# Kernel optimization log

Hardware: AMD Instinct MI355X
Metric: run time of the kernel (lower is better)

## Reference

```python
"""Two-layer interleaved hybrid decoder trunk (causal).

Layer i uses token mixer (i mod 2): 0 -> chunked causal gMLP spatial gating,
1 -> sliding-window (128) grouped-query attention with learned per-head sinks
and partial rotary. Each layer is a macaron block:
  x += 1/2 * SwiGLU(RMSNorm(x))
  x += TokenMixer(RMSNorm(x))
  x += 1/2 * SwiGLU(RMSNorm(x))
  x += sigmoid(RMSNorm(x) @ W_gate) * (p[i] @ W_proj)      (per-layer embedding)
followed at the end by one final RMSNorm.

Inputs: x (BATCH, SEQ, D_MODEL) float32, p (DEPTH, BATCH, SEQ, 256) float32,
plus all weights. Output: (BATCH, SEQ, D_MODEL).
"""
import jax, jax.numpy as jnp
from jax import lax

D_MODEL = 2048
BATCH = 4
SEQ = 4096
DEPTH = 2

N_MIXERS = 2
N_GMLP_LAYERS = (DEPTH + 1) // 2
N_SWA_LAYERS = DEPTH // 2
D_FF = 5632
FFN_RESIDUAL_WEIGHT = 0.5
PLE_DIM = 256
RMS_EPS = 1e-6
LN_EPS = 1e-5
CHUNK = 128
GMLP_WIDTH = 2 * D_MODEL
GMLP_GROUPS = 16
GMLP_GROUP_DIM = GMLP_WIDTH // GMLP_GROUPS
N_Q_HEADS = 32
N_KV_HEADS = 4
HEAD_DIM = 64
Q_PER_KV = N_Q_HEADS // N_KV_HEADS
WINDOW = 128
ROPE_THETA = 500000.0
ROPE_DIM = HEAD_DIM // 4


def rms_norm(x, g):
    xf = x.astype(jnp.float32)
    y = xf * lax.rsqrt(jnp.mean(xf * xf, axis=-1, keepdims=True) + RMS_EPS)
    return (y * g.astype(jnp.float32)).astype(x.dtype)


def layer_norm(x, g, b):
    xf = x.astype(jnp.float32)
    mu = jnp.mean(xf, axis=-1, keepdims=True)
    var = jnp.mean(jnp.square(xf - mu), axis=-1, keepdims=True)
    y = (xf - mu) * lax.rsqrt(var + LN_EPS)
    return (y * g.astype(jnp.float32) + b.astype(jnp.float32)).astype(x.dtype)


def swiglu(h, w1, w3, w2):
    return (jax.nn.silu(h @ w1) * (h @ w3)) @ w2


def gmlp_chunk_mixer(h, w_in, ln_g, ln_b, w_s, b_s, w_out):
    """Causal chunked spatial gating: out = W_out (u * (W_s v + b)).
    w_s: (G, CHUNK, CHUNK) per channel group, lower-triangular incl. diagonal."""
    B, S, _ = h.shape
    z = jax.nn.gelu(h @ w_in, approximate=False)
    u, v = jnp.split(z, 2, axis=-1)
    v = layer_norm(v, ln_g, ln_b)
    v = v.reshape(B, S // CHUNK, CHUNK, GMLP_GROUPS, GMLP_GROUP_DIM)
    causal = jnp.tril(jnp.ones((CHUNK, CHUNK), dtype=bool))
    w = jnp.where(causal[None], w_s, jnp.zeros((), w_s.dtype))
    s = jnp.einsum('gts,bcsgd->bctgd', w, v) + b_s.T[:, :, None]
    gated = u * s.reshape(B, S, GMLP_WIDTH)
    return gated @ w_out


def rope_tables(S):
    inv_freq = ROPE_THETA ** (-jnp.arange(0, ROPE_DIM, 2, dtype=jnp.float32) / ROPE_DIM)
    ang = jnp.arange(S, dtype=jnp.float32)[:, None] * inv_freq[None, :]
    return jnp.cos(ang), jnp.sin(ang)


def apply_partial_rope(x, cos, sin):
    """x: (B,S,H,HEAD_DIM); rotate first ROPE_DIM dims (half-split pairs)."""
    half = ROPE_DIM // 2
    c = cos[:, None, :].astype(x.dtype)
    s = sin[:, None, :].astype(x.dtype)
    x1 = x[..., :half]
    x2 = x[..., half:ROPE_DIM]
    return jnp.concatenate([x1 * c - x2 * s, x2 * c + x1 * s, x[..., ROPE_DIM:]], axis=-1)


def swa_sink_attention(h, wq, bq, wk, bk, wv, bv, sinks, wo, bo):
    """Causal sliding-window GQA (window WINDOW incl. self) with per-head sink logits,
    evaluated on banded blocks: each 128-query block sees its own and the previous key block."""
    B, S, _ = h.shape
    NB = S // WINDOW
    q = (h @ wq + bq).reshape(B, S, N_Q_HEADS, HEAD_DIM)
    k = (h @ wk + bk).reshape(B, S, N_KV_HEADS, HEAD_DIM)
    v = (h @ wv + bv).reshape(B, S, N_KV_HEADS, HEAD_DIM)
    cos, sin = rope_tables(S)
    q = apply_partial_rope(q, cos, sin)
    k = apply_partial_rope(k, cos, sin)
    q = q.reshape(B, NB, WINDOW, N_KV_HEADS, Q_PER_KV, HEAD_DIM)
    k = k.reshape(B, NB, WINDOW, N_KV_HEADS, HEAD_DIM)
    v = v.reshape(B, NB, WINDOW, N_KV_HEADS, HEAD_DIM)
    pad = ((0, 0), (1, 0), (0, 0), (0, 0), (0, 0))
    kb = jnp.concatenate([jnp.pad(k, pad)[:, :-1], k], axis=2)
    vb = jnp.concatenate([jnp.pad(v, pad)[:, :-1], v], axis=2)
    scores = jnp.einsum('bnqkgd,bnskd->bnkgqs', q, kb).astype(jnp.float32) * (HEAD_DIM ** -0.5)
    qpos = jnp.arange(WINDOW)[:, None] + WINDOW
    kpos = jnp.arange(2 * WINDOW)[None, :]
    diff = qpos - kpos
    band = (diff >= 0) & (diff < WINDOW)
    has_prev = (jnp.arange(NB) > 0)[:, None, None]
    valid = jnp.where(has_prev, band[None], (band & (kpos >= WINDOW))[None])
    scores = jnp.where(valid[None, :, None, None], scores, -jnp.inf)
    sink = sinks.astype(jnp.float32).reshape(N_KV_HEADS, Q_PER_KV)[None, None, :, :, None, None]
    m = jnp.maximum(jnp.max(scores, axis=-1, keepdims=True), sink)
    e = jnp.exp(scores - m)
    denom = jnp.sum(e, axis=-1, keepdims=True) + jnp.exp(sink - m)
    probs = (e / denom).astype(vb.dtype)
    o = jnp.einsum('bnkgqs,bnskd->bnqkgd', probs, vb).reshape(B, S, N_Q_HEADS * HEAD_DIM)
    return o @ wo + bo


def per_layer_embedding(x, p_i, g, w_gate, w_proj):
    gate = jax.nn.sigmoid(rms_norm(x, g) @ w_gate)
    return gate * (p_i @ w_proj)


def setup_inputs(seed: int = 0) -> dict:
    key = jax.random.key(seed)
    ks = iter(jax.random.split(key, 40))
    f32 = jnp.float32

    def dense(shape, scale=1.0):
        return jax.random.normal(next(ks), shape, f32) * (scale * shape[-2] ** -0.5)

    def gain(shape):
        return 1.0 + 0.02 * jax.random.normal(next(ks), shape, f32)

    def bias(shape, s=0.02):
        return s * jax.random.normal(next(ks), shape, f32)

    out_scale = (2.0 * DEPTH) ** -0.5
    NA, NBL = N_GMLP_LAYERS, N_SWA_LAYERS
    QW = N_Q_HEADS * HEAD_DIM
    KW = N_KV_HEADS * HEAD_DIM
    return {
        "x": jax.random.normal(next(ks), (BATCH, SEQ, D_MODEL), f32),
        "p": jax.random.normal(next(ks), (DEPTH, BATCH, SEQ, PLE_DIM), f32),
        "ffn1_norm": gain((DEPTH, D_MODEL)),
        "ffn1_w1": dense((DEPTH, D_MODEL, D_FF)),
        "ffn1_w3": dense((DEPTH, D_MODEL, D_FF)),
        "ffn1_w2": dense((DEPTH, D_FF, D_MODEL), out_scale),
        "mix_norm": gain((DEPTH, D_MODEL)),
        "ffn2_norm": gain((DEPTH, D_MODEL)),
        "ffn2_w1": dense((DEPTH, D_MODEL, D_FF)),
        "ffn2_w3": dense((DEPTH, D_MODEL, D_FF)),
        "ffn2_w2": dense((DEPTH, D_FF, D_MODEL), out_scale),
        "ple_norm": gain((DEPTH, D_MODEL)),
        "ple_w_gate": dense((DEPTH, D_MODEL, D_MODEL)),
        "ple_w_proj": dense((DEPTH, PLE_DIM, D_MODEL), out_scale),
        "gmlp_w_in": dense((NA, D_MODEL, 2 * GMLP_WIDTH)),
        "gmlp_ln_g": gain((NA, GMLP_WIDTH)),
        "gmlp_ln_b": bias((NA, GMLP_WIDTH)),
        "gmlp_w_s": dense((NA, GMLP_GROUPS, CHUNK, CHUNK), 0.5),
        "gmlp_b_s": 1.0 + bias((NA, GMLP_GROUPS, CHUNK)),
        "gmlp_w_out": dense((NA, GMLP_WIDTH, D_MODEL), out_scale),
        "swa_wq": dense((NBL, D_MODEL, QW)),
        "swa_bq": bias((NBL, QW)),
        "swa_wk": dense((NBL, D_MODEL, KW)),
        "swa_bk": bias((NBL, KW)),
        "swa_wv": dense((NBL, D_MODEL, KW)),
        "swa_bv": bias((NBL, KW)),
        "swa_sinks": 0.5 * jax.random.normal(next(ks), (NBL, N_Q_HEADS), f32),
        "swa_wo": dense((NBL, QW, D_MODEL), out_scale),
        "swa_bo": bias((NBL, D_MODEL)),
        "final_norm": gain((D_MODEL,)),
    }


def reference(x, p, ffn1_norm, ffn1_w1, ffn1_w3, ffn1_w2, mix_norm,
              ffn2_norm, ffn2_w1, ffn2_w3, ffn2_w2,
              ple_norm, ple_w_gate, ple_w_proj,
              gmlp_w_in, gmlp_ln_g, gmlp_ln_b, gmlp_w_s, gmlp_b_s, gmlp_w_out,
              swa_wq, swa_bq, swa_wk, swa_bk, swa_wv, swa_bv, swa_sinks, swa_wo, swa_bo,
              final_norm):
    for i in range(DEPTH):
        x = x + FFN_RESIDUAL_WEIGHT * swiglu(rms_norm(x, ffn1_norm[i]), ffn1_w1[i], ffn1_w3[i], ffn1_w2[i])
        h = rms_norm(x, mix_norm[i])
        j = i // N_MIXERS
        if i % N_MIXERS == 0:
            x = x + gmlp_chunk_mixer(h, gmlp_w_in[j], gmlp_ln_g[j], gmlp_ln_b[j],
                                     gmlp_w_s[j], gmlp_b_s[j], gmlp_w_out[j])
        else:
            x = x + swa_sink_attention(h, swa_wq[j], swa_bq[j], swa_wk[j], swa_bk[j],
                                       swa_wv[j], swa_bv[j], swa_sinks[j], swa_wo[j], swa_bo[j])
        x = x + FFN_RESIDUAL_WEIGHT * swiglu(rms_norm(x, ffn2_norm[i]), ffn2_w1[i], ffn2_w3[i], ffn2_w2[i])
        x = x + per_layer_embedding(x, p[i], ple_norm[i], ple_w_gate[i], ple_w_proj[i])
    return rms_norm(x, final_norm)
```

## Files before the change

### kernel.hip

```cpp
#include <hip/hip_runtime.h>
#include <cstdio>
#include <cstdint>
#include <cmath>
namespace pg8 {
#define PG8_LAS __attribute__((address_space(3)))
typedef unsigned short bf16_t;
typedef short bf16x8 __attribute__((ext_vector_type(8)));
typedef float f32x4 __attribute__((ext_vector_type(4)));
typedef unsigned u32x4 __attribute__((ext_vector_type(4)));
constexpr int BM = 256, BK = 64, HALF = 128, HTB = HALF * BK * 2  , STAGE_BYTES = 8 * HTB, NXCD = 8, WGM = 8;

__host__ __device__ __forceinline__ int lds_byte(int r, int c) { const int st = (r >> 4) * 2 + (c >> 5), rr = r & 15, cc = c & 31, ob = rr * 64 + cc * 2; return st * 1024 + (ob ^ (((ob >> 9) & 1) << 5)); }
__host__ __device__ __forceinline__ void stage_rc(int b, int& R, int& C) { const int st = b / 1024, sb = b % 1024, swz = sb ^ (((sb >> 9) & 1) << 5); R = (st >> 1) * 16 + swz / 64; C = (st & 1) * 32 + (swz % 64) / 2; }
__host__ __device__ __forceinline__ int perm32(int rho) { const int n = rho >> 4, i = rho & 15; return 8 * (i >> 2) + 4 * n + (i & 3); }

struct Unit { int pm, pn; };
struct Gemm { const bf16_t* A; const bf16_t* Bt; int M, N, K, lda; };

struct StaticOrder {
    int nM, nN, nwg, G, c;
    __host__ __device__ void init(int M, int N, int G_, int c_) { nM = M / BM; nN = N / BM; nwg = nM * nN; G = G_; c = c_; }
    __host__ __device__ bool next(int i, Unit& u) const {
        const long L = (long)i * G + c; if (L >= nwg) return false;
        int wgid = (int)L; { const int q = nwg / NXCD, r = nwg % NXCD, xcd = wgid % NXCD, off = wgid / NXCD; wgid = (xcd < r ? xcd * (q + 1) : r * (q + 1) + (xcd - r) * q) + off; }
        const int nig = WGM * nN, gid = wgid / nig, fm = gid * WGM, gsz = (nM - fm) < WGM ? (nM - fm) : WGM;
        u.pm = fm + ((wgid % nig) % gsz); u.pn = (wgid % nig) / gsz; return true;
    }
    __device__ __forceinline__ void a_ready(const Unit&) const {}
    __device__ __forceinline__ void done(const Unit&) const {}
};

__device__ __forceinline__ unsigned cvt_pk_bf16(float lo, float hi) { unsigned r; asm volatile("v_cvt_pk_bf16_f32 %0, %1, %2" : "=v"(r) : "v"(lo), "v"(hi)); return r; }
typedef float f32x2 __attribute__((ext_vector_type(2)));
__device__ __forceinline__ f32x2 gelu_pk(f32x2 v) {
    const f32x2 av = __builtin_elementwise_abs(v), d = av * 0.2316418882f + 1.0f;
    f32x2 t; t.x = __builtin_amdgcn_rcpf(d.x); t.y = __builtin_amdgcn_rcpf(d.y);
    f32x2 q = t * 0.5307027145f + (-0.7265760135f); q = q * t + 0.7107068705f; q = q * t + (-0.142248368f); q = q * t + 0.127414796f; q = q * t;
    const f32x2 s = (v * v) * (-0.72134752044f);
    f32x2 e; e.x = __builtin_amdgcn_exp2f(s.x); e.y = __builtin_amdgcn_exp2f(s.y);
    const f32x2 m = v * (q * e), r = v - m;
    f32x2 o; o.x = v.x < 0.f ? m.x : r.x; o.y = v.y < 0.f ? m.y : r.y; return o;
}
constexpr int XD = 2048;
typedef unsigned u32x2 __attribute__((ext_vector_type(2)));
__device__ __forceinline__ float row_rstd(const float* ssqp, int row, int fq) {
    const f32x4* p = (const f32x4*)(ssqp + (size_t)row * 32 + fq * 8);
    const f32x4 a = p[0], b = p[1];
    float s = ((a[0] + a[1]) + (a[2] + a[3])) + ((b[0] + b[1]) + (b[2] + b[3]));
    s += __shfl_xor(s, 16); s += __shfl_xor(s, 32);
    return __builtin_amdgcn_rsqf(s * (1.0f / 2048.0f) + 1e-6f);
}
__device__ __forceinline__ float sigmoid_f(float z) { return __builtin_amdgcn_rcpf(1.0f + __builtin_amdgcn_exp2f(z * -1.4426950408889634f)); }
__device__ __forceinline__ u32x4 pack8(const f32x4& v0, const f32x4& v1) { u32x4 w; w.x = cvt_pk_bf16(v0[0], v0[1]); w.y = cvt_pk_bf16(v0[2], v0[3]); w.z = cvt_pk_bf16(v1[0], v1[1]); w.w = cvt_pk_bf16(v1[2], v1[3]); return w; }
__device__ __forceinline__ float bf_lo(unsigned w) { return __uint_as_float(w << 16); }
__device__ __forceinline__ float bf_hi(unsigned w) { return __uint_as_float(w & 0xffff0000u); }

struct EpiSwiGLU {
    static constexpr bool PERM = true, AFTER_DRAIN = false;
    bf16_t* H; int ldh; const float* ssqp;
    __device__ __forceinline__ void operator()(const f32x4 (&acc)[2][2][4][2], const Unit& u, int wr, int wc, int fr, int fq) const {
        const int row0 = u.pm * BM + wr * 64 + fr, col0 = u.pn * HALF + wc * 32 + 8 * fq;
#pragma unroll
        for (int ai = 0; ai < 2; ++ai)
#pragma unroll
            for (int m = 0; m < 4; ++m) { const int row = row0 + ai * HALF + m * 16; const float rs = row_rstd(ssqp, row, fq);
                f32x4 h[2];
#pragma unroll
                for (int n = 0; n < 2; ++n) { const f32x4 a = acc[ai][0][m][n] * rs, b = acc[ai][1][m][n] * rs;
#pragma unroll
                    for (int e = 0; e < 4; ++e) h[n][e] = a[e] * b[e] * sigmoid_f(a[e]); }
                *(u32x4*)(H + (size_t)row * ldh + col0) = pack8(h[0], h[1]); }
    }
};
struct EpiResid {
    static constexpr bool PERM = true, AFTER_DRAIN = false;
    const float* xin; float* xout; bf16_t* xb; float* ssq_out; const float* bias; float alpha;
    __device__ __forceinline__ void operator()(const f32x4 (&acc)[2][2][4][2], const Unit& u, int wr, int wc, int fr, int fq) const {
        const int row0 = u.pm * BM + wr * 64 + fr, col0 = u.pn * BM + wc * 32 + 8 * fq;
        f32x4 bv[2][2];
#pragma unroll
        for (int bj = 0; bj < 2; ++bj)
#pragma unroll
            for (int n = 0; n < 2; ++n) bv[bj][n] = bias ? *(const f32x4*)(bias + col0 + bj * HALF + 4 * n) : (f32x4){0.f, 0.f, 0.f, 0.f};
#pragma unroll
        for (int ai = 0; ai < 2; ++ai)
#pragma unroll
            for (int m = 0; m < 4; ++m) { const int row = row0 + ai * HALF + m * 16; const size_t off = (size_t)row * XD + col0; float ss = 0.f;
#pragma unroll
                for (int bj = 0; bj < 2; ++bj) {
                    const f32x4 x0 = *(const f32x4*)(xin + off + bj * HALF), x1 = *(const f32x4*)(xin + off + bj * HALF + 4);
                    const f32x4 v0 = x0 + acc[ai][bj][m][0] * alpha + bv[bj][0], v1 = x1 + acc[ai][bj][m][1] * alpha + bv[bj][1];
                    *(f32x4*)(xout + off + bj * HALF) = v0; *(f32x4*)(xout + off + bj * HALF + 4) = v1;
                    *(u32x4*)(xb + off + bj * HALF) = pack8(v0, v1);
                    ss += (v0[0] * v0[0] + v0[1] * v0[1]) + (v0[2] * v0[2] + v0[3] * v0[3]) + (v1[0] * v1[0] + v1[1] * v1[1]) + (v1[2] * v1[2] + v1[3] * v1[3]); }
                ss += __shfl_xor(ss, 16); ss += __shfl_xor(ss, 32);
                if (fq == 0) ssq_out[(size_t)row * 32 + u.pn * 4 + wc] = ss;
                if (m & 1) asm volatile("" ::: "memory"); }
    }
};
struct EpiGelu {
    static constexpr bool PERM = true, AFTER_DRAIN = false;
    bf16_t* Z; int ldz; const float* ssqp; float* vstat;
    __device__ __forceinline__ void operator()(const f32x4 (&acc)[2][2][4][2], const Unit& u, int wr, int wc, int fr, int fq) const {
        const int row0 = u.pm * BM + wr * 64 + fr, col0 = u.pn * BM + wc * 32 + 8 * fq;
#pragma unroll
        for (int ai = 0; ai < 2; ++ai)
#pragma unroll
            for (int m = 0; m < 4; ++m) { const int row = row0 + ai * HALF + m * 16; const float rs = row_rstd(ssqp, row, fq); float s1 = 0.f, s2 = 0.f;
#pragma unroll
                for (int bj = 0; bj < 2; ++bj) { f32x4 v0 = acc[ai][bj][m][0] * rs, v1 = acc[ai][bj][m][1] * rs;
                    const f32x2 a = gelu_pk((f32x2){v0[0], v0[1]}), b = gelu_pk((f32x2){v0[2], v0[3]}), c = gelu_pk((f32x2){v1[0], v1[1]}), d = gelu_pk((f32x2){v1[2], v1[3]});
                    v0 = (f32x4){a.x, a.y, b.x, b.y}; v1 = (f32x4){c.x, c.y, d.x, d.y};
                    *(u32x4*)(Z + (size_t)row * ldz + col0 + bj * HALF) = pack8(v0, v1);
                    s1 += ((v0[0] + v0[1]) + (v0[2] + v0[3])) + ((v1[0] + v1[1]) + (v1[2] + v1[3]));
                    s2 += (v0[0] * v0[0] + v0[1] * v0[1]) + (v0[2] * v0[2] + v0[3] * v0[3]) + (v1[0] * v1[0] + v1[1] * v1[1]) + (v1[2] * v1[2] + v1[3] * v1[3]); }
                if (u.pn >= 16) { s1 += __shfl_xor(s1, 16); s1 += __shfl_xor(s1, 32); s2 += __shfl_xor(s2, 16); s2 += __shfl_xor(s2, 32);
                    if (fq == 0) *(f32x2*)(vstat + ((size_t)row * 64 + (u.pn - 16) * 4 + wc) * 2) = (f32x2){s1, s2}; } }
    }
};
struct EpiQKV {
    static constexpr bool PERM = true, AFTER_DRAIN = false;
    bf16_t* O; int ldo; const float* ssqp; const float* bq; const float* bk; const float* bv;
    __device__ __forceinline__ void operator()(const f32x4 (&acc)[2][2][4][2], const Unit& u, int wr, int wc, int fr, int fq) const {
        const int row0 = u.pm * BM + wr * 64 + fr, cin = wc * 32 + 8 * fq, col0 = u.pn * BM + cin;
        const float* bp = bq ? (u.pn < 8 ? bq + u.pn * BM : (u.pn == 8 ? bk : bv)) + cin : nullptr;
        f32x4 bvv[2][2];
#pragma unroll
        for (int bj = 0; bj < 2; ++bj)
#pragma unroll
            for (int n = 0; n < 2; ++n) bvv[bj][n] = bp ? *(const f32x4*)(bp + bj * HALF + 4 * n) : (f32x4){0.f, 0.f, 0.f, 0.f};
#pragma unroll
        for (int ai = 0; ai < 2; ++ai)
#pragma unroll
            for (int m = 0; m < 4; ++m) { const int row = row0 + ai * HALF + m * 16; const float rs = ssqp ? row_rstd(ssqp, row, fq) : 1.0f;
#pragma unroll
                for (int bj = 0; bj < 2; ++bj) *(u32x4*)(O + (size_t)row * ldo + col0 + bj * HALF) = pack8(acc[ai][bj][m][0] * rs + bvv[bj][0], acc[ai][bj][m][1] * rs + bvv[bj][1]); }
    }
};
struct EpiPLE {
    static constexpr bool PERM = true, AFTER_DRAIN = false;
    float* x; bf16_t* xb; float* ssq_out; const float* ssqp; const bf16_t* pj;
    __device__ __forceinline__ void operator()(const f32x4 (&acc)[2][2][4][2], const Unit& u, int wr, int wc, int fr, int fq) const {
        const int row0 = u.pm * BM + wr * 64 + fr, col0 = u.pn * BM + wc * 32 + 8 * fq;
#pragma unroll
        for (int ai = 0; ai < 2; ++ai)
#pragma unroll
            for (int m = 0; m < 4; ++m) { const int row = row0 + ai * HALF + m * 16; const size_t off = (size_t)row * XD + col0; const float rs = row_rstd(ssqp, row, fq); float ss = 0.f;
#pragma unroll
                for (int bj = 0; bj < 2; ++bj) {
                    const f32x4 x0 = *(const f32x4*)(x + off + bj * HALF), x1 = *(const f32x4*)(x + off + bj * HALF + 4);
                    const u32x4 pw = *(const u32x4*)(pj + off + bj * HALF);
                    const f32x4 p0 = (f32x4){bf_lo(pw.x), bf_hi(pw.x), bf_lo(pw.y), bf_hi(pw.y)}, p1 = (f32x4){bf_lo(pw.z), bf_hi(pw.z), bf_lo(pw.w), bf_hi(pw.w)};
                    f32x4 v0, v1;
#pragma unroll
                    for (int e = 0; e < 4; ++e) { v0[e] = x0[e] + sigmoid_f(acc[ai][bj][m][0][e] * rs) * p0[e]; v1[e] = x1[e] + sigmoid_f(acc[ai][bj][m][1][e] * rs) * p1[e]; }
                    *(f32x4*)(x + off + bj * HALF) = v0; *(f32x4*)(x + off + bj * HALF + 4) = v1;
                    *(u32x4*)(xb + off + bj * HALF) = pack8(v0, v1);
                    ss += (v0[0] * v0[0] + v0[1] * v0[1]) + (v0[2] * v0[2] + v0[3] * v0[3]) + (v1[0] * v1[0] + v1[1] * v1[1]) + (v1[2] * v1[2] + v1[3] * v1[3]); }
                ss += __shfl_xor(ss, 16); ss += __shfl_xor(ss, 32);
                if (fq == 0) ssq_out[(size_t)row * 32 + u.pn * 4 + wc] = ss;
                if (m & 1) asm volatile("" ::: "memory"); }
    }
};

template <class Epi, class Sched, bool ALIGN_EPI = false, bool SP2 = false>
__device__ __forceinline__ void gemm_phase(PG8_LAS unsigned char* lds, const Gemm g, const Sched& S, const Epi& E) {
    const int tid = threadIdx.x, wid = __builtin_amdgcn_readfirstlane(tid >> 6), lane = tid & 63, wr = wid >> 2, wc = wid & 3, fr = lane & 15, fq = lane >> 4;
    const int K = g.K, nt = K / BK;
    unsigned voffA[2], voffB[2];
#pragma unroll
    for (int i = 0; i < 2; ++i) { int R, C; stage_rc(tid * 16 + i * 8192, R, C); const int Rb = Epi::PERM ? ((R & ~31) + perm32(R & 31)) : R;
        voffA[i] = (unsigned)(R * g.lda + C) * 2u; voffB[i] = (unsigned)(Rb * K + C) * 2u; }
    const size_t kstep = (size_t)(BK * 2);
    const size_t hstepA = (size_t)HALF * g.lda * 2, hstepB = (size_t)HALF * K * 2;
    const size_t tstepA = 2 * hstepA, tstepB = 2 * hstepB;
    const unsigned ldsw = (unsigned)wid * 1024u;
    const int aoff = lds_byte(wr * 64 + fr, fq * 8), boff = lds_byte(wc * 32 + fr, fq * 8);
#define PG8_SA(b, h) (((b) * 2 + (h)) * HTB)
#define PG8_SB(b, h) ((4 + (b) * 2 + (h)) * HTB)
#define PG8_STAGE(bufoff, gbase, voff) do { _Pragma("unroll") for (int _i = 0; _i < 2; ++_i) \
        __builtin_amdgcn_global_load_lds((const unsigned*)((const char*)(gbase) + (voff)[_i]), (PG8_LAS unsigned*)(lds + (bufoff) + ldsw + _i * 8192), 16, 0, 0); } while (0)
#define PG8_LDA(dst, b, h) do { _Pragma("unroll") for (int m = 0; m < 4; ++m) _Pragma("unroll") for (int k = 0; k < 2; ++k) dst[m][k] = *(const PG8_LAS bf16x8*)(lds + PG8_SA(b, h) + aoff + m * 2048 + k * 1024); } while (0)
#define PG8_LDB(dst, b, h) do { _Pragma("unroll") for (int n = 0; n < 2; ++n) _Pragma("unroll") for (int k = 0; k < 2; ++k) dst[n][k] = *(const PG8_LAS bf16x8*)(lds + PG8_SB(b, h) + boff + n * 2048 + k * 1024); } while (0)
#define PG8_MMA(ai, bj, At, Bt) do { __builtin_amdgcn_s_setprio(1); _Pragma("unroll") for (int m = 0; m < 4; ++m) _Pragma("unroll") for (int n = 0; n < 2; ++n) _Pragma("unroll") for (int k = 0; k < 2; ++k) \
        acc[ai][bj][m][n] = __builtin_amdgcn_mfma_f32_16x16x32_bf16(Bt[n][k], At[m][k], acc[ai][bj][m][n], 0, 0, 0); __builtin_amdgcn_s_setprio(0); } while (0)
#define PG8_WAIT_V(n) asm volatile("s_waitcnt vmcnt(" #n ")" ::: "memory")
#define PG8_WAIT_L(n) asm volatile("s_waitcnt lgkmcnt(" #n ")" ::: "memory")
#define PG8_BAR __builtin_amdgcn_s_barrier()
#define PG8_SCHED __builtin_amdgcn_sched_barrier(0)
    Unit cur, nxt; int ui = 0;
    if (!S.next(0, cur)) return;
    f32x4 acc[2][2][4][2];
#pragma unroll
    for (int a = 0; a < 2; ++a)
#pragma unroll
        for (int b = 0; b < 2; ++b)
#pragma unroll
            for (int m = 0; m < 4; ++m)
#pragma unroll
                for (int n = 0; n < 2; ++n) acc[a][b][m][n] = (f32x4){0.f, 0.f, 0.f, 0.f};
    bf16x8 At[4][2], B0[2][2], B1[2][2];
    const char* cA = (const char*)g.A + (size_t)cur.pm * tstepA; const char* cB = (const char*)g.Bt + (size_t)cur.pn * tstepB;
    S.a_ready(cur);
    if constexpr (SP2) {
        PG8_STAGE(PG8_SB(0, 0), cB, voffB); PG8_STAGE(PG8_SB(0, 1), cB + hstepB, voffB); PG8_STAGE(PG8_SA(0, 0), cA, voffA); PG8_STAGE(PG8_SA(0, 1), cA + hstepA, voffA);
        if (wr == 1) PG8_BAR;
        PG8_WAIT_V(2); PG8_BAR;
        PG8_STAGE(PG8_SB(1, 0), cB + kstep, voffB); PG8_STAGE(PG8_SA(1, 0), cA + kstep, voffA); PG8_STAGE(PG8_SB(1, 1), cB + hstepB + kstep, voffB);
        PG8_WAIT_V(6); PG8_BAR;
    } else {
        PG8_STAGE(PG8_SB(0, 0), cB, voffB); PG8_STAGE(PG8_SA(0, 0), cA, voffA); PG8_STAGE(PG8_SB(0, 1), cB + hstepB, voffB); PG8_STAGE(PG8_SA(0, 1), cA + hstepA, voffA);
        if (wr == 1) PG8_BAR;
        PG8_WAIT_V(4); PG8_BAR;
        PG8_STAGE(PG8_SB(1, 0), cB + kstep, voffB); PG8_STAGE(PG8_SA(1, 0), cA + kstep, voffA); PG8_STAGE(PG8_SB(1, 1), cB + hstepB + kstep, voffB);
        PG8_WAIT_V(6); PG8_BAR;
    }
    for (;;) {
        const bool has_next = S.next(ui + 1, nxt);
        const char* nA = has_next ? (const char*)g.A + (size_t)nxt.pm * tstepA : cA; const char* nB = has_next ? (const char*)g.Bt + (size_t)nxt.pn * tstepB : cB;
        for (int t = 0; t < nt; t += 2) {
            const bool last = (t == nt - 2);
            const char* a1 = cA + (size_t)(t + 1) * kstep;
            const char* a2 = last ? nA : cA + (size_t)(t + 2) * kstep; const char* b2 = last ? nB : cB + (size_t)(t + 2) * kstep;
            const char* a3 = a2 + kstep; const char* b3 = b2 + kstep;
            if (last && has_next) S.a_ready(nxt);
            if constexpr (SP2) {
            PG8_LDB(B0, 0, 0); PG8_LDB(B1, 0, 1); PG8_SCHED; PG8_LDA(At, 0, 0); PG8_STAGE(PG8_SA(1, 1), a1 + hstepA, voffA);
            PG8_WAIT_V(8); PG8_WAIT_L(0); PG8_BAR; PG8_MMA(0, 0, At, B0); PG8_MMA(0, 1, At, B1); PG8_BAR; PG8_SCHED;
            PG8_LDA(At, 0, 1); PG8_STAGE(PG8_SB(0, 0), b2, voffB); PG8_STAGE(PG8_SB(0, 1), b2 + hstepB, voffB); PG8_STAGE(PG8_SA(0, 0), a2, voffA);
            PG8_WAIT_V(8); PG8_WAIT_L(0); PG8_BAR; PG8_MMA(1, 0, At, B0); PG8_MMA(1, 1, At, B1); PG8_BAR; PG8_SCHED;
            PG8_LDB(B0, 1, 0); PG8_LDB(B1, 1, 1); PG8_SCHED; PG8_LDA(At, 1, 0); PG8_STAGE(PG8_SA(0, 1), a2 + hstepA, voffA);
            PG8_WAIT_V(8); PG8_WAIT_L(0); PG8_BAR; PG8_MMA(0, 0, At, B0); PG8_MMA(0, 1, At, B1); PG8_BAR; PG8_SCHED;
            PG8_LDA(At, 1, 1); PG8_STAGE(PG8_SB(1, 0), b3, voffB); PG8_STAGE(PG8_SB(1, 1), b3 + hstepB, voffB); PG8_STAGE(PG8_SA(1, 0), a3, voffA);
            PG8_WAIT_V(8); PG8_WAIT_L(0); PG8_BAR; PG8_MMA(1, 0, At, B0); PG8_MMA(1, 1, At, B1); PG8_BAR; PG8_SCHED;
            } else {
            PG8_LDB(B0, 0, 0); PG8_SCHED; PG8_LDA(At, 0, 0); PG8_STAGE(PG8_SA(1, 1), a1 + hstepA, voffA);
            PG8_WAIT_L(8); PG8_BAR; PG8_WAIT_L(0); PG8_MMA(0, 0, At, B0); PG8_BAR; PG8_SCHED;
            PG8_LDB(B1, 0, 1); PG8_STAGE(PG8_SB(0, 0), b2, voffB);
            PG8_BAR; PG8_WAIT_L(0); PG8_MMA(0, 1, At, B1); PG8_BAR;
            PG8_LDA(At, 0, 1); PG8_STAGE(PG8_SA(0, 0), a2, voffA);
            PG8_BAR; PG8_WAIT_L(0); PG8_MMA(1, 0, At, B0); PG8_BAR; PG8_SCHED;
            PG8_STAGE(PG8_SB(0, 1), b2 + hstepB, voffB);
            PG8_WAIT_V(6); PG8_BAR; PG8_MMA(1, 1, At, B1); PG8_BAR;
            PG8_LDB(B0, 1, 0); PG8_SCHED; PG8_LDA(At, 1, 0); PG8_STAGE(PG8_SA(0, 1), a2 + hstepA, voffA);
            PG8_WAIT_L(8); PG8_BAR; PG8_WAIT_L(0); PG8_MMA(0, 0, At, B0); PG8_BAR; PG8_SCHED;
            PG8_LDB(B1, 1, 1); PG8_STAGE(PG8_SB(1, 0), b3, voffB);
            PG8_BAR; PG8_WAIT_L(0); PG8_MMA(0, 1, At, B1); PG8_BAR;
            PG8_LDA(At, 1, 1); PG8_STAGE(PG8_SA(1, 0), a3, voffA);
            PG8_BAR; PG8_WAIT_L(0); PG8_MMA(1, 0, At, B0); PG8_BAR; PG8_SCHED;
            PG8_STAGE(PG8_SB(1, 1), b3 + hstepB, voffB);
            PG8_WAIT_V(6); PG8_BAR; PG8_MMA(1, 1, At, B1); PG8_BAR;
            }
        }
        if constexpr (ALIGN_EPI) { if (wr == 0) PG8_BAR; }
        if constexpr (!Epi::AFTER_DRAIN) { E(acc, cur, wr, wc, fr, fq); S.done(cur); }
        if (!has_next) break;
#pragma unroll
        for (int a = 0; a < 2; ++a)
#pragma unroll
            for (int b = 0; b < 2; ++b)
#pragma unroll
                for (int m = 0; m < 4; ++m)
#pragma unroll
                    for (int n = 0; n < 2; ++n) acc[a][b][m][n] = (f32x4){0.f, 0.f, 0.f, 0.f};
        cur = nxt; cA = nA; cB = nB; ++ui;
        if constexpr (ALIGN_EPI) { if (wr == 1) PG8_BAR; }
    }
    PG8_WAIT_V(0);
    if constexpr (!ALIGN_EPI) { if (wr == 0) PG8_BAR; }
    PG8_BAR;
    if constexpr (Epi::AFTER_DRAIN) { E.fused(acc, cur, wr, wc, fr, fq, lds, wid, lane); S.done(cur); }
#undef PG8_SA
#undef PG8_SB
#undef PG8_STAGE
#undef PG8_LDA
#undef PG8_LDB
#undef PG8_MMA
#undef PG8_WAIT_V
#undef PG8_WAIT_L
#undef PG8_BAR
#undef PG8_SCHED
}
}
#include <hip/hip_cooperative_groups.h>
namespace cg = cooperative_groups;
#ifndef MK_MULTI
#define MK_MULTI 1
#endif
#define LAS __attribute__((address_space(3)))
typedef unsigned short bf16;
typedef float f32x4 __attribute__((ext_vector_type(4)));
typedef float f32x2 __attribute__((ext_vector_type(2)));
typedef unsigned u32x4 __attribute__((ext_vector_type(4)));
typedef unsigned u32x2 __attribute__((ext_vector_type(2)));
typedef short bf16x8 __attribute__((ext_vector_type(8)));
typedef short s16x4 __attribute__((ext_vector_type(4)));

constexpr int BATCH = 4, SEQ = 4096, M = BATCH * SEQ, D = 2048, FF = 5632, PLE = 256, GW = 4096, NQH = 32, NKV = 4, HD = 64, QKVW = 2560;
constexpr int NPHASE = 18;
constexpr size_t MiB = 1u << 20;
constexpr size_t WS_ROPE = 1 * MiB, WS_SS0 = 2 * MiB, WS_SS1 = 4 * MiB, WS_VSTAT = 6 * MiB, WS_PB = 16 * MiB, WS_XB0 = 32 * MiB, WS_XB1 = 96 * MiB, WS_PJ = 160 * MiB, WS_BIG = 224 * MiB;
constexpr size_t WS_W13 = 480 * MiB, SZ_W13 = (size_t)2 * FF * D * 2;
constexpr size_t WS_W2 = WS_W13 + 4 * SZ_W13, SZ_W2 = (size_t)D * FF * 2;
constexpr size_t WS_WG = WS_W2 + 4 * SZ_W2, SZ_WG = (size_t)D * D * 2;
constexpr size_t WS_WP = WS_WG + 2 * SZ_WG, SZ_WP = (size_t)D * PLE * 2;
constexpr size_t WS_WIN = WS_WP + 2 * SZ_WP, WS_WOUT = WS_WIN + (size_t)2 * GW * D * 2, WS_WQKV = WS_WOUT + (size_t)D * GW * 2, WS_WO = WS_WQKV + (size_t)QKVW * D * 2, WS_END = WS_WO + (size_t)D * D * 2;
constexpr int LDS_BYTES = 135168;

__device__ __forceinline__ unsigned f2bf(float f) { unsigned u = __builtin_bit_cast(unsigned, f); return (u + 0x7fffu + ((u >> 16) & 1u)) >> 16; }
__device__ __forceinline__ unsigned pk2(float lo, float hi) { return f2bf(lo) | (f2bf(hi) << 16); }
__device__ __forceinline__ float bflo(unsigned w) { return __uint_as_float(w << 16); }
__device__ __forceinline__ float bfhi(unsigned w) { return __uint_as_float(w & 0xffff0000u); }
__device__ __forceinline__ float wave_sum(float v) {
#pragma unroll
    for (int o = 1; o < 64; o <<= 1) v += __shfl_xor(v, o);
    return v;
}
#define LDS_WAIT() asm volatile("s_waitcnt lgkmcnt(0)" ::: "memory")

struct Args { const float* in[30]; float* out; unsigned char* ws; float invf[8]; int lo, hi; };

__device__ __forceinline__ void transpose_item(const float* W, int K, int N, bf16* WT, const float* gain, int mode, int row_off, LAS float* scr, int item, int lane) {
    const int nblk = N / 32, kb = item / nblk, nb = item % nblk, k0 = 64 * kb, n0 = 32 * nb;
#pragma unroll 8
    for (int i = 0; i < 32; ++i) { const int kk = 2 * i + (lane >> 5); float v = W[(size_t)(k0 + kk) * N + n0 + (lane & 31)]; if (gain) v *= gain[k0 + kk]; scr[kk * 33 + (lane & 31)] = v; }
    LDS_WAIT(); asm volatile("" ::: "memory");
    const int c = lane & 7;
#pragma unroll
    for (int j = 0; j < 4; ++j) { const int n = (lane >> 3) + 8 * j; const LAS float* s = scr + (8 * c) * 33 + n;
        u32x4 o; o.x = pk2(s[0 * 33], s[1 * 33]); o.y = pk2(s[2 * 33], s[3 * 33]); o.z = pk2(s[4 * 33], s[5 * 33]); o.w = pk2(s[6 * 33], s[7 * 33]);
        const int ng = n0 + n, drow = mode ? (((ng >> 7) << 8) + (ng & 127) + row_off) : (row_off + ng);
        *(u32x4*)(WT + (size_t)drow * K + k0 + 8 * c) = o; }
    LDS_WAIT(); asm volatile("" ::: "memory");
}
__device__ __forceinline__ void p0_prologue(const Args& a, LAS unsigned char* lds) {
    const int tid = threadIdx.x, lane = tid & 63, wave = tid >> 6, G = gridDim.x;
    LAS float* scr = (LAS float*)(lds + wave * 16384);
    const int gw = blockIdx.x * 8 + wave, NGW = G * 8;
    unsigned char* ws = a.ws;
    constexpr int I_UP = (D / 64) * (FF / 32), I_DN = (FF / 64) * (D / 32), I_DD = (D / 64) * (D / 32), I_PJ = (PLE / 64) * (D / 32), I_IN = (D / 64) * (2 * GW / 32), I_OUT = (GW / 64) * (D / 32), I_KV = (D / 64) * (256 / 32);
    constexpr int I_LAYER = 4 * I_UP + 2 * I_DN + I_DD + I_PJ;
    constexpr int NITEMS = 2 * I_LAYER + I_IN + I_OUT + 2 * I_DD + 2 * I_KV;
    for (int it = gw; it < NITEMS; it += NGW) {
        int r = it; const float* src = nullptr; int K = 0, N = 0; bf16* dst = nullptr; const float* gain = nullptr; int mode = 0, off = 0; bool hit = false;
#define JOB(CNT, SRC, KK, NN, DST, GAIN, MODE, OFF) if (!hit) { if (r < (CNT)) { src = (SRC); K = (KK); N = (NN); dst = (bf16*)(DST); gain = (GAIN); mode = (MODE); off = (OFF); hit = true; } else r -= (CNT); }
        if (r < 2 * I_LAYER) { const int l = r / I_LAYER; r -= l * I_LAYER;
            JOB(I_UP, a.in[3] + (size_t)l * D * FF, D, FF, ws + WS_W13 + (size_t)(0 * 2 + l) * SZ_W13, a.in[2] + l * D, 1, 0)
            JOB(I_UP, a.in[4] + (size_t)l * D * FF, D, FF, ws + WS_W13 + (size_t)(0 * 2 + l) * SZ_W13, a.in[2] + l * D, 1, 128)
            JOB(I_DN, a.in[5] + (size_t)l * D * FF, FF, D, ws + WS_W2 + (size_t)(0 * 2 + l) * SZ_W2, nullptr, 0, 0)
            JOB(I_UP, a.in[8] + (size_t)l * D * FF, D, FF, ws + WS_W13 + (size_t)(1 * 2 + l) * SZ_W13, a.in[7] + l * D, 1, 0)
            JOB(I_UP, a.in[9] + (size_t)l * D * FF, D, FF, ws + WS_W13 + (size_t)(1 * 2 + l) * SZ_W13, a.in[7] + l * D, 1, 128)
            JOB(I_DN, a.in[10] + (size_t)l * D * FF, FF, D, ws + WS_W2 + (size_t)(1 * 2 + l) * SZ_W2, nullptr, 0, 0)
            JOB(I_DD, a.in[12] + (size_t)l * D * D, D, D, ws + WS_WG + (size_t)l * SZ_WG, a.in[11] + l * D, 0, 0)
            JOB(I_PJ, a.in[13] + (size_t)l * PLE * D, PLE, D, ws + WS_WP + (size_t)l * SZ_WP, nullptr, 0, 0)
        } else { r -= 2 * I_LAYER;
            JOB(I_IN, a.in[14], D, 2 * GW, ws + WS_WIN, a.in[6], 0, 0)
            JOB(I_OUT, a.in[19], GW, D, ws + WS_WOUT, nullptr, 0, 0)
            JOB(I_DD, a.in[20], D, D, ws + WS_WQKV, a.in[6] + D, 0, 0)
            JOB(I_KV, a.in[22], D, 256, ws + WS_WQKV, a.in[6] + D, 0, 2048)
            JOB(I_KV, a.in[24], D, 256, ws + WS_WQKV, a.in[6] + D, 0, 2304)
            JOB(I_DD, a.in[27], D, D, ws + WS_WO, nullptr, 0, 0)
        }
#undef JOB
        if (hit) transpose_item(src, K, N, dst, gain, mode, off, scr, r, lane);
    }
    { const float* x = a.in[0]; bf16* xb = (bf16*)(ws + WS_XB0); float* ss0 = (float*)(ws + WS_SS0);
      for (int m = gw; m < M; m += NGW) { const f32x4* xr = (const f32x4*)(x + (size_t)m * D) + lane; u32x2* o8 = (u32x2*)(xb + (size_t)m * D) + lane; float s = 0.f;
#pragma unroll
          for (int j = 0; j < 8; ++j) { const f32x4 v = xr[64 * j]; s += (v[0] * v[0] + v[1] * v[1]) + (v[2] * v[2] + v[3] * v[3]); u32x2 w; w.x = pk2(v[0], v[1]); w.y = pk2(v[2], v[3]); o8[64 * j] = w; }
          s = wave_sum(s); if (lane < 32) ss0[(size_t)m * 32 + lane] = lane == 0 ? s : 0.f; } }
    { const float* p = a.in[1]; bf16* pb = (bf16*)(ws + WS_PB); const size_t n8 = (size_t)2 * M * PLE / 8;
      for (size_t i = (size_t)blockIdx.x * 512 + tid; i < n8; i += (size_t)G * 512) { const f32x4 v0 = *(const f32x4*)(p + i * 8), v1 = *(const f32x4*)(p + i * 8 + 4);
          u32x4 w; w.x = pk2(v0[0], v0[1]); w.y = pk2(v0[2], v0[3]); w.z = pk2(v1[0], v1[1]); w.w = pk2(v1[2], v1[3]); *(u32x4*)(pb + i * 8) = w; } }
    { f32x2* rt = (f32x2*)(ws + WS_ROPE);
      for (int i = blockIdx.x * 512 + tid; i < SEQ * 8; i += G * 512) { const int pos = i >> 3, j = i & 7;
          const float ang = __fmul_rn((float)pos, a.invf[j]); const double rev = (double)ang * 0.15915494309189535; const float fr = (float)(rev - __builtin_rint(rev));
          rt[i] = (f32x2){__builtin_amdgcn_cosf(fr), __builtin_amdgcn_sinf(fr)}; } }
}

__device__ __forceinline__ s16x4 tr_read(const LAS bf16* p) { return __builtin_bit_cast(s16x4, __builtin_amdgcn_ds_read_tr16_b64_v4i16((LAS s16x4*)p)); }

__device__ __forceinline__ void spatial_phase(LAS unsigned char* lds, bf16* Z, const float* vstat, const float* lng, const float* lnb, const float* wsp, const float* bsp) {
    const int tid = threadIdx.x, lane = tid & 63, wid = tid >> 6, fr = lane & 15, fq = lane >> 4, q4 = (lane & 15) >> 2, p4 = lane & 3;
    constexpr int WP = 136, VP = 272;
    LAS bf16* Wl = (LAS bf16*)lds;
    LAS bf16* Vl = (LAS bf16*)(lds + 128 * WP * 2);
    LAS float* MU = (LAS float*)(lds + 128 * WP * 2 + 128 * VP * 2);
    LAS float* RS = MU + 128;
    const int th = wid >> 2, cq = wid & 3;
    for (int idx = blockIdx.x; idx < (M / 128) * 16; idx += gridDim.x) {
        const int chunk = idx >> 4, g = idx & 15; const size_t rowb = (size_t)chunk * 128;
        { const int row = tid >> 2, qq = tid & 3; const f32x4* sp = (const f32x4*)(vstat + ((rowb + row) * 64 + qq * 16) * 2); float s1 = 0.f, s2 = 0.f;
#pragma unroll
          for (int j = 0; j < 8; ++j) { const f32x4 v = sp[j]; s1 += v[0] + v[2]; s2 += v[1] + v[3]; }
          s1 += __shfl_xor(s1, 1); s1 += __shfl_xor(s1, 2); s2 += __shfl_xor(s2, 1); s2 += __shfl_xor(s2, 2);
          const float mean = s1 * (1.0f / GW), var = fmaxf(s2 * (1.0f / GW) - mean * mean, 0.f);
          if (qq == 0) { MU[row] = mean; RS[row] = __builtin_amdgcn_rsqf(var + 1e-5f); } }
        { const float* wg = wsp + (size_t)g * 128 * 128;
#pragma unroll
          for (int j = 0; j < 8; ++j) { const int e = tid + 512 * j, t = e >> 5, s4 = (e & 31) * 4; f32x4 v = *(const f32x4*)(wg + t * 128 + s4);
#pragma unroll
              for (int k = 0; k < 4; ++k) if (s4 + k > t) v[k] = 0.f;
              u32x2 w; w.x = pk2(v[0], v[1]); w.y = pk2(v[2], v[3]); *(LAS u32x2*)(Wl + t * WP + s4) = w; } }
        __syncthreads();
        { const int c8 = (tid & 31) * 8; const int ch = g * 256 + c8;
          const f32x4 g0 = *(const f32x4*)(lng + ch), g1 = *(const f32x4*)(lng + ch + 4), b0 = *(const f32x4*)(lnb + ch), b1 = *(const f32x4*)(lnb + ch + 4);
#pragma unroll
          for (int j = 0; j < 8; ++j) { const int s = (tid >> 5) + 16 * j; const u32x4 w = *(const u32x4*)(Z + (rowb + s) * (2 * GW) + GW + ch); const float mu = MU[s], rs = RS[s];
              f32x4 v0 = (f32x4){bflo(w.x), bfhi(w.x), bflo(w.y), bfhi(w.y)}, v1 = (f32x4){bflo(w.z), bfhi(w.z), bflo(w.w), bfhi(w.w)};
              v0 = (v0 - mu) * rs * g0 + b0; v1 = (v1 - mu) * rs * g1 + b1;
              u32x4 o; o.x = pk2(v0[0], v0[1]); o.y = pk2(v0[2], v0[3]); o.z = pk2(v1[0], v1[1]); o.w = pk2(v1[2], v1[3]); *(LAS u32x4*)(Vl + s * VP + c8) = o; } }
        __syncthreads();
        f32x4 acc[4][4];
#pragma unroll
        for (int i = 0; i < 4; ++i)
#pragma unroll
            for (int j = 0; j < 4; ++j) acc[i][j] = (f32x4){0.f, 0.f, 0.f, 0.f};
#pragma unroll
        for (int ks = 0; ks < 4; ++ks) {
            bf16x8 wf[4], vf[4];
#pragma unroll
            for (int tt = 0; tt < 4; ++tt) wf[tt] = *(const LAS bf16x8*)(Wl + (th * 64 + tt * 16 + fr) * WP + ks * 32 + fq * 8);
#pragma unroll
            for (int ct = 0; ct < 4; ++ct) { const LAS bf16* vp = Vl + (ks * 32 + 8 * fq + q4) * VP + cq * 64 + ct * 16 + 4 * p4;
                const s16x4 lo = tr_read(vp), hi = tr_read(vp + 4 * VP); vf[ct] = (bf16x8){lo[0], lo[1], lo[2], lo[3], hi[0], hi[1], hi[2], hi[3]}; }
#pragma unroll
            for (int ct = 0; ct < 4; ++ct)
#pragma unroll
                for (int tt = 0; tt < 4; ++tt) acc[ct][tt] = __builtin_amdgcn_mfma_f32_16x16x32_bf16(vf[ct], wf[tt], acc[ct][tt], 0, 0, 0);
        }
#pragma unroll
        for (int tt = 0; tt < 4; ++tt) { const int t = th * 64 + tt * 16 + fr; const float bsv = bsp[g * 128 + t];
#pragma unroll
            for (int ct = 0; ct < 4; ++ct) { bf16* up = Z + (rowb + t) * (2 * GW) + g * 256 + cq * 64 + ct * 16 + 4 * fq; const u32x2 w = *(const u32x2*)up;
                u32x2 o; o.x = pk2(bflo(w.x) * (acc[ct][tt][0] + bsv), bfhi(w.x) * (acc[ct][tt][1] + bsv)); o.y = pk2(bflo(w.y) * (acc[ct][tt][2] + bsv), bfhi(w.y) * (acc[ct][tt][3] + bsv)); *(u32x2*)up = o; } }
        __syncthreads();
    }
}

__device__ __forceinline__ void attn_phase(LAS unsigned char* lds, const bf16* QKV, bf16* O, const float* rope, const float* sinks) {
    const int tid = threadIdx.x, lane = tid & 63, wid = tid >> 6, fr = lane & 15, fq = lane >> 4, q4 = (lane & 15) >> 2, p4 = lane & 3;
    constexpr int KP = 72;
    LAS bf16* Kl = (LAS bf16*)lds;
    LAS bf16* Vl = (LAS bf16*)(lds + 272 * KP * 2);
    const int NB = SEQ / 128;
    for (int idx = blockIdx.x; idx < BATCH * NB * NKV; idx += gridDim.x) {
        const int kh = idx & 3, nb = (idx >> 2) % NB, b = idx / (4 * NB);
        { const int r = tid >> 1, half = tid & 1; const int pos = (nb - 1) * 128 + r;
          u32x4 kw[4], vw[4];
          if (pos >= 0) { const bf16* kp = QKV + ((size_t)b * SEQ + pos) * QKVW + 2048 + kh * 64 + half * 32;
#pragma unroll
              for (int c = 0; c < 4; ++c) { kw[c] = *(const u32x4*)(kp + 8 * c); vw[c] = *(const u32x4*)(kp + 256 + 8 * c); }
              if (half == 0) { const f32x4* rp = (const f32x4*)(rope + (size_t)pos * 16);
                  const f32x4 r0 = rp[0], r1 = rp[1], r2 = rp[2], r3 = rp[3];
                  const float cs[8] = {r0[0], r0[2], r1[0], r1[2], r2[0], r2[2], r3[0], r3[2]}, sn[8] = {r0[1], r0[3], r1[1], r1[3], r2[1], r2[3], r3[1], r3[3]};
                  float x1[8], x2[8];
#pragma unroll
                  for (int e = 0; e < 4; ++e) { x1[2 * e] = bflo(kw[0][e]); x1[2 * e + 1] = bfhi(kw[0][e]); x2[2 * e] = bflo(kw[1][e]); x2[2 * e + 1] = bfhi(kw[1][e]); }
#pragma unroll
                  for (int e = 0; e < 4; ++e) { kw[0][e] = pk2(x1[2 * e] * cs[2 * e] - x2[2 * e] * sn[2 * e], x1[2 * e + 1] * cs[2 * e + 1] - x2[2 * e + 1] * sn[2 * e + 1]);
                                                kw[1][e] = pk2(x2[2 * e] * cs[2 * e] + x1[2 * e] * sn[2 * e], x2[2 * e + 1] * cs[2 * e + 1] + x1[2 * e + 1] * sn[2 * e + 1]); } }
          } else {
#pragma unroll
              for (int c = 0; c < 4; ++c) { kw[c] = (u32x4){0u, 0u, 0u, 0u}; vw[c] = (u32x4){0u, 0u, 0u, 0u}; } }
#pragma unroll
          for (int c = 0; c < 4; ++c) { *(LAS u32x4*)(Kl + r * KP + half * 32 + 8 * c) = kw[c]; *(LAS u32x4*)(Vl + r * KP + half * 32 + 8 * c) = vw[c]; }
          if (tid < 32) {
#pragma unroll
              for (int c = 0; c < 4; ++c) { *(LAS u32x4*)(Kl + (256 + r) * KP + half * 32 + 8 * c) = (u32x4){0u, 0u, 0u, 0u}; *(LAS u32x4*)(Vl + (256 + r) * KP + half * 32 + 8 * c) = (u32x4){0u, 0u, 0u, 0u}; } } }
        __syncthreads();
        const int qh = kh * 8 + wid; const float sink = sinks[qh];
        for (int a = 0; a < 8; ++a) {
            const int qi = a * 16 + fr, qpos_abs = nb * 128 + qi; const size_t qrow = (size_t)b * SEQ + qpos_abs;
            bf16x8 qf[2];
            { const bf16* qp = QKV + qrow * QKVW + qh * 64 + fq * 8; u32x4 w0 = *(const u32x4*)qp; const u32x4 w1 = *(const u32x4*)(qp + 32);
              const f32x4* rp = (const f32x4*)(rope + (size_t)qpos_abs * 16); const f32x4 r0 = rp[0], r1 = rp[1], r2 = rp[2], r3 = rp[3];
              const float cs[8] = {r0[0], r0[2], r1[0], r1[2], r2[0], r2[2], r3[0], r3[2]}, sn[8] = {r0[1], r0[3], r1[1], r1[3], r2[1], r2[3], r3[1], r3[3]};
              u32x4 pw; pw.x = __shfl_xor(w0.x, 16); pw.y = __shfl_xor(w0.y, 16); pw.z = __shfl_xor(w0.z, 16); pw.w = __shfl_xor(w0.w, 16);
              const float sg = fq == 0 ? -1.f : 1.f;
              u32x4 rw;
#pragma unroll
              for (int e = 0; e < 4; ++e) { const float xa = bflo(w0[e]), xb = bfhi(w0[e]), pa = bflo(pw[e]), pb = bfhi(pw[e]);
                  rw[e] = pk2(xa * cs[2 * e] + sg * pa * sn[2 * e], xb * cs[2 * e + 1] + sg * pb * sn[2 * e + 1]); }
              if (fq < 2) w0 = rw;
              qf[0] = __builtin_bit_cast(bf16x8, w0); qf[1] = __builtin_bit_cast(bf16x8, w1); }
            f32x4 sc[10];
#pragma unroll
            for (int j = 0; j < 10; ++j) { const LAS bf16* kp = Kl + ((a + j) * 16 + fr) * KP + fq * 8;
                f32x4 z = (f32x4){0.f, 0.f, 0.f, 0.f};
                z = __builtin_amdgcn_mfma_f32_16x16x32_bf16(*(const LAS bf16x8*)kp, qf[0], z, 0, 0, 0);
                z = __builtin_amdgcn_mfma_f32_16x16x32_bf16(*(const LAS bf16x8*)(kp + 32), qf[1], z, 0, 0, 0);
                sc[j] = z; }
            const int qpos = 128 + qi; float mx = -INFINITY;
#pragma unroll
            for (int j = 0; j < 10; ++j)
#pragma unroll
                for (int e = 0; e < 4; ++e) { const int kpos = (a + j) * 16 + 4 * fq + e; const bool valid = (kpos <= qpos) && (kpos > qpos - 128) && (nb > 0 || kpos >= 128);
                    const float s = valid ? sc[j][e] * 0.125f : -INFINITY; sc[j][e] = s; mx = fmaxf(mx, s); }
            mx = fmaxf(mx, __shfl_xor(mx, 16)); mx = fmaxf(mx, __shfl_xor(mx, 32)); mx = fmaxf(mx, sink);
            float l = 0.f;
#pragma unroll
            for (int j = 0; j < 10; ++j)
#pragma unroll
                for (int e = 0; e < 4; ++e) { const float p = __expf(sc[j][e] - mx); sc[j][e] = p; l += p; }
            l += __shfl_xor(l, 16); l += __shfl_xor(l, 32); l += __expf(sink - mx);
            const float rl = 1.0f / l;
            f32x4 oacc[4];
#pragma unroll
            for (int c = 0; c < 4; ++c) oacc[c] = (f32x4){0.f, 0.f, 0.f, 0.f};
#pragma unroll
            for (int j2 = 0; j2 < 5; ++j2) {
                u32x4 pwv; pwv.x = pk2(sc[2 * j2][0], sc[2 * j2][1]); pwv.y = pk2(sc[2 * j2][2], sc[2 * j2][3]); pwv.z = pk2(sc[2 * j2 + 1][0], sc[2 * j2 + 1][1]); pwv.w = pk2(sc[2 * j2 + 1][2], sc[2 * j2 + 1][3]);
                const bf16x8 pf = __builtin_bit_cast(bf16x8, pwv);
#pragma unroll
                for (int c = 0; c < 4; ++c) { const LAS bf16* vp = Vl + ((a + 2 * j2) * 16 + 4 * fq + q4) * KP + 16 * c + 4 * p4;
                    const s16x4 lo = tr_read(vp), hi = tr_read(vp + 16 * KP);
                    const bf16x8 vf = (bf16x8){lo[0], lo[1], lo[2], lo[3], hi[0], hi[1], hi[2], hi[3]};
                    oacc[c] = __builtin_amdgcn_mfma_f32_16x16x32_bf16(vf, pf, oacc[c], 0, 0, 0); }
            }
            bf16* op = O + qrow * D + qh * 64 + 4 * fq;
#pragma unroll
            for (int c = 0; c < 4; ++c) { u32x2 w; w.x = pk2(oacc[c][0] * rl, oacc[c][1] * rl); w.y = pk2(oacc[c][2] * rl, oacc[c][3] * rl); *(u32x2*)(op + 16 * c) = w; }
        }
        __syncthreads();
    }
}

__device__ __forceinline__ void final_phase(float* x, const float* ssq, const float* gn) {
    const int tid = threadIdx.x, lane = tid & 63, wave = tid >> 6; const int gw = blockIdx.x * 8 + wave, NGW = gridDim.x * 8;
    for (int m = gw; m < M; m += NGW) { float s = ssq[(size_t)m * 32 + (lane & 31)];
#pragma unroll
        for (int o = 1; o < 32; o <<= 1) s += __shfl_xor(s, o);
        const float rs = __builtin_amdgcn_rsqf(s * (1.0f / D) + 1e-6f); f32x4* xr = (f32x4*)(x + (size_t)m * D) + lane; const f32x4* gr = (const f32x4*)gn + lane;
#pragma unroll
        for (int j = 0; j < 8; ++j) xr[64 * j] = xr[64 * j] * rs * gr[64 * j]; }
}

#define IN(k) (lo <= (k) && (k) < hi)
#define SEAM(k) do { if (IN(k) && IN((k) + 1)) cg::this_grid().sync(); } while (0)
template <int F, int L> __device__ __forceinline__ void ph_ffn_up(const Args& a, LAS unsigned char* lds) {
    unsigned char* ws = a.ws;
    pg8::Gemm g{(const bf16*)(ws + WS_XB0), (const bf16*)(ws + WS_W13 + (size_t)(F * 2 + L) * SZ_W13), M, 2 * FF, D, D}; pg8::StaticOrder S; S.init(M, 2 * FF, gridDim.x, blockIdx.x);
    pg8::EpiSwiGLU E{(bf16*)(ws + WS_BIG), FF, (const float*)(ws + WS_SS0)};
    pg8::gemm_phase<pg8::EpiSwiGLU, pg8::StaticOrder, true, true>(lds, g, S, E);
}
template <int L> __device__ __forceinline__ void ph_ple_proj(const Args& a, LAS unsigned char* lds) {
    unsigned char* ws = a.ws;
    pg8::Gemm g{(const bf16*)(ws + WS_PB) + (size_t)L * M * PLE, (const bf16*)(ws + WS_WP + (size_t)L * SZ_WP), M, D, PLE, PLE}; pg8::StaticOrder S; S.init(M, D, gridDim.x, blockIdx.x);
    pg8::EpiQKV E{(bf16*)(ws + WS_PJ), D, nullptr, nullptr, nullptr, nullptr};
    pg8::gemm_phase<pg8::EpiQKV, pg8::StaticOrder, true, true>(lds, g, S, E);
}
template <int F, int L> __device__ __forceinline__ void ph_ffn_down(const Args& a, LAS unsigned char* lds) {
    unsigned char* ws = a.ws;
    pg8::Gemm g{(const bf16*)(ws + WS_BIG), (const bf16*)(ws + WS_W2 + (size_t)(F * 2 + L) * SZ_W2), M, D, FF, FF}; pg8::StaticOrder S; S.init(M, D, gridDim.x, blockIdx.x);
    pg8::EpiResid E{(F == 0 && L == 0) ? a.in[0] : a.out, a.out, (bf16*)(ws + WS_XB1), (float*)(ws + WS_SS1), nullptr, 0.5f};
    pg8::gemm_phase<pg8::EpiResid, pg8::StaticOrder, true, true>(lds, g, S, E);
}
template <int L> __device__ __forceinline__ void ph_mix_out(const Args& a, LAS unsigned char* lds) {
    unsigned char* ws = a.ws;
    pg8::Gemm g = (L == 0) ? pg8::Gemm{(const bf16*)(ws + WS_BIG), (const bf16*)(ws + WS_WOUT), M, D, GW, 2 * GW}
                           : pg8::Gemm{(const bf16*)(ws + WS_BIG) + (size_t)M * QKVW, (const bf16*)(ws + WS_WO), M, D, D, D};
    pg8::StaticOrder S; S.init(M, D, gridDim.x, blockIdx.x);
    pg8::EpiResid E{a.out, a.out, (bf16*)(ws + WS_XB0), (float*)(ws + WS_SS0), L == 0 ? nullptr : a.in[28], 1.0f};
    pg8::gemm_phase<pg8::EpiResid, pg8::StaticOrder, true, true>(lds, g, S, E);
}
template <int L> __device__ __forceinline__ void ph_mix_in(const Args& a, LAS unsigned char* lds) {
    unsigned char* ws = a.ws;
    if constexpr (L == 0) {
        pg8::Gemm g{(const bf16*)(ws + WS_XB1), (const bf16*)(ws + WS_WIN), M, 2 * GW, D, D}; pg8::StaticOrder S; S.init(M, 2 * GW, gridDim.x, blockIdx.x);
        pg8::EpiGelu E{(bf16*)(ws + WS_BIG), 2 * GW, (const float*)(ws + WS_SS1), (float*)(ws + WS_VSTAT)};
        pg8::gemm_phase<pg8::EpiGelu, pg8::StaticOrder, true, true>(lds, g, S, E);
    } else {
        pg8::Gemm g{(const bf16*)(ws + WS_XB1), (const bf16*)(ws + WS_WQKV), M, QKVW, D, D}; pg8::StaticOrder S; S.init(M, QKVW, gridDim.x, blockIdx.x);
        pg8::EpiQKV E{(bf16*)(ws + WS_BIG), QKVW, (const float*)(ws + WS_SS1), a.in[21], a.in[23], a.in[25]};
        pg8::gemm_phase<pg8::EpiQKV, pg8::StaticOrder, true, true>(lds, g, S, E);
    }
}
template <int L> __device__ __forceinline__ void ph_ple_gate(const Args& a, LAS unsigned char* lds) {
    unsigned char* ws = a.ws;
    pg8::Gemm g{(const bf16*)(ws + WS_XB1), (const bf16*)(ws + WS_WG + (size_t)L * SZ_WG), M, D, D, D}; pg8::StaticOrder S; S.init(M, D, gridDim.x, blockIdx.x);
    pg8::EpiPLE E{a.out, (bf16*)(ws + WS_XB0), (float*)(ws + WS_SS0), (const float*)(ws + WS_SS1), (const bf16*)(ws + WS_PJ)};
    pg8::gemm_phase<pg8::EpiPLE, pg8::StaticOrder, true, true>(lds, g, S, E);
}
template <int L> __device__ __forceinline__ void layer(const Args& a, LAS unsigned char* lds, const int lo, const int hi) {
    constexpr int P = 1 + 8 * L; unsigned char* ws = a.ws;
    if (IN(P + 0)) ph_ffn_up<0, L>(a, lds);
    SEAM(P + 0);
    if (IN(P + 1)) ph_ffn_down<0, L>(a, lds);
    SEAM(P + 1);
    if (IN(P + 2)) ph_mix_in<L>(a, lds);
    SEAM(P + 2);
    if (IN(P + 3)) {
        if constexpr (L == 0) spatial_phase(lds, (bf16*)(ws + WS_BIG), (const float*)(ws + WS_VSTAT), a.in[15], a.in[16], a.in[17], a.in[18]);
        else attn_phase(lds, (const bf16*)(ws + WS_BIG), (bf16*)(ws + WS_BIG) + (size_t)M * QKVW, (const float*)(ws + WS_ROPE), a.in[26]);
    }
    SEAM(P + 3);
    if (IN(P + 4)) ph_mix_out<L>(a, lds);
    SEAM(P + 4);
    if (IN(P + 5)) { ph_ffn_up<1, L>(a, lds); ph_ple_proj<L>(a, lds); }
    SEAM(P + 5);
    if (IN(P + 6)) ph_ffn_down<1, L>(a, lds);
    SEAM(P + 6);
    if (IN(P + 7)) ph_ple_gate<L>(a, lds);
    SEAM(P + 7);
}
__global__ void __launch_bounds__(512, 2) mega_fwd(Args a) {
    extern __shared__ __attribute__((aligned(16))) unsigned char lds_raw[];
    LAS unsigned char* lds = (LAS unsigned char*)lds_raw;
    const int lo = a.lo, hi = a.hi;
    if (IN(0)) p0_prologue(a, lds);
    SEAM(0);
    layer<0>(a, lds, lo, hi);
    layer<1>(a, lds, lo, hi);
    if (IN(NPHASE - 1)) final_phase(a.out, (const float*)(a.ws + WS_SS0), a.in[29]);
}
#undef IN
#undef SEAM

extern "C" void kernel_launch(void* const* d_in, const int* in_sizes, int n_in, void* d_out, int out_size, void* d_ws, size_t ws_size, hipStream_t stream) {
    static int grid = 0;
    if (grid == 0) {
        if (n_in != 30 || in_sizes[0] != M * D || out_size != M * D || ws_size < WS_END) { fprintf(stderr, "kernel_launch: unexpected shapes / workspace (n_in %d, in0 %d, out %d, ws %zu, need %zu)\n", n_in, n_in > 0 ? in_sizes[0] : -1, out_size, ws_size, (size_t)WS_END); grid = -1; return; }
        int dev = 0, cus = 0, per_cu = 0;
        if (hipGetDevice(&dev) != hipSuccess || hipDeviceGetAttribute(&cus, hipDeviceAttributeMultiprocessorCount, dev) != hipSuccess) { grid = -1; return; }
        if (hipFuncSetAttribute((const void*)mega_fwd, hipFuncAttributeMaxDynamicSharedMemorySize, LDS_BYTES) != hipSuccess) { fprintf(stderr, "kernel_launch: hipFuncSetAttribute failed\n"); grid = -1; return; }
        if (hipOccupancyMaxActiveBlocksPerMultiprocessor(&per_cu, (const void*)mega_fwd, 512, LDS_BYTES) != hipSuccess || per_cu < 1) { fprintf(stderr, "kernel_launch: occupancy query says %d blocks per CU\n", per_cu); per_cu = 1; }
        (void)hipGetLastError();
        grid = cus * (per_cu > 1 ? 1 : per_cu);
    }
    if (grid < 0) return;
    Args a{};
    for (int i = 0; i < 30; ++i) a.in[i] = (const float*)d_in[i];
    a.out = (float*)d_out; a.ws = (unsigned char*)d_ws;
    for (int j = 0; j < 8; ++j) a.invf[j] = (float)pow(500000.0, -(double)(2 * j) / 16.0);
#if MK_MULTI
    for (int ph = 0; ph < NPHASE; ++ph) { a.lo = ph; a.hi = ph + 1; hipLaunchKernelGGL(mega_fwd, dim3(grid), dim3(512), LDS_BYTES, stream, a); }
#else
    a.lo = 0; a.hi = NPHASE;
    void* args[] = {&a};
    hipError_t e = hipLaunchCooperativeKernel((const void*)mega_fwd, dim3(grid), dim3(512), args, LDS_BYTES, stream);
    if (e != hipSuccess) fprintf(stderr, "kernel_launch: cooperative launch failed: %s (grid %d)\n", hipGetErrorString(e), grid);
#endif
}
```

Measured before the change: 6.676 ms.

## Tile-major bf16 activations, LDS-staged rstd, team barriers and single-launch mode

```diff
diff --git a/kernel.hip b/kernel.hip
--- a/kernel.hip
+++ b/kernel.hip
@@ -15,7 +15,7 @@
 __host__ __device__ __forceinline__ int perm32(int rho) { const int n = rho >> 4, i = rho & 15; return 8 * (i >> 2) + 4 * n + (i & 3); }
 
 struct Unit { int pm, pn; };
-struct Gemm { const bf16_t* A; const bf16_t* Bt; int M, N, K, lda; };
+struct Gemm { const bf16_t* A; const bf16_t* Bt; int M, N, K, lda; size_t a_tstep; int a_blk, a_sh; };
 
 struct StaticOrder {
     int nM, nN, nwg, G, c;
@@ -50,6 +50,7 @@
     s += __shfl_xor(s, 16); s += __shfl_xor(s, 32);
     return __builtin_amdgcn_rsqf(s * (1.0f / 2048.0f) + 1e-6f);
 }
+__device__ __forceinline__ float tile_rstd(const PG8_LAS float* rsl, const float* ssqp, int row, int fq) { return rsl ? rsl[row & (BM - 1)] : row_rstd(ssqp, row, fq); }
 __device__ __forceinline__ float sigmoid_f(float z) { return __builtin_amdgcn_rcpf(1.0f + __builtin_amdgcn_exp2f(z * -1.4426950408889634f)); }
 __device__ __forceinline__ u32x4 pack8(const f32x4& v0, const f32x4& v1) { u32x4 w; w.x = cvt_pk_bf16(v0[0], v0[1]); w.y = cvt_pk_bf16(v0[2], v0[3]); w.z = cvt_pk_bf16(v1[0], v1[1]); w.w = cvt_pk_bf16(v1[2], v1[3]); return w; }
 __device__ __forceinline__ float bf_lo(unsigned w) { return __uint_as_float(w << 16); }
@@ -57,26 +58,36 @@
 
 struct EpiSwiGLU {
     static constexpr bool PERM = true, AFTER_DRAIN = false;
-    bf16_t* H; int ldh; const float* ssqp;
+    bf16_t* H; size_t pstride; const float* ssqp; const PG8_LAS float* rsl;
     __device__ __forceinline__ void operator()(const f32x4 (&acc)[2][2][4][2], const Unit& u, int wr, int wc, int fr, int fq) const {
         const int row0 = u.pm * BM + wr * 64 + fr, col0 = u.pn * HALF + wc * 32 + 8 * fq;
+        float rs[2][4];
+#pragma unroll
+        for (int ai = 0; ai < 2; ++ai) {
+#pragma unroll
+            for (int m = 0; m < 4; ++m) rs[ai][m] = tile_rstd(rsl, ssqp, row0 + ai * HALF + m * 16, fq);
+            asm volatile("" ::: "memory"); }
+        asm volatile("" ::: "memory");
 #pragma unroll
         for (int ai = 0; ai < 2; ++ai)
 #pragma unroll
-            for (int m = 0; m < 4; ++m) { const int row = row0 + ai * HALF + m * 16; const float rs = row_rstd(ssqp, row, fq);
+            for (int m = 0; m < 4; ++m) { const int row = row0 + ai * HALF + m * 16; const float r = rs[ai][m];
                 f32x4 h[2];
 #pragma unroll
-                for (int n = 0; n < 2; ++n) { const f32x4 a = acc[ai][0][m][n] * rs, b = acc[ai][1][m][n] * rs;
+                for (int n = 0; n < 2; ++n) { const f32x4 a = acc[ai][0][m][n] * r, b = acc[ai][1][m][n] * r;
 #pragma unroll
                     for (int e = 0; e < 4; ++e) h[n][e] = a[e] * b[e] * sigmoid_f(a[e]); }
-                *(u32x4*)(H + (size_t)row * ldh + col0) = pack8(h[0], h[1]); }
+                *(u32x4*)(H + (size_t)u.pm * pstride + (size_t)u.pn * 32768 + (size_t)(wr * 64 + fr + ai * HALF + m * 16) * HALF + wc * 32 + 8 * fq) = pack8(h[0], h[1]); }
     }
 };
-struct EpiResid {
+__device__ __forceinline__ void unpack8(const u32x4& w, f32x4& v0, f32x4& v1) { v0 = (f32x4){bf_lo(w.x), bf_hi(w.x), bf_lo(w.y), bf_hi(w.y)}; v1 = (f32x4){bf_lo(w.z), bf_hi(w.z), bf_lo(w.w), bf_hi(w.w)}; }
+template <bool F32IN> struct EpiResid {
     static constexpr bool PERM = true, AFTER_DRAIN = false;
-    const float* xin; float* xout; bf16_t* xb; float* ssq_out; const float* bias; float alpha;
+    static constexpr int NB = F32IN ? 2 : 4;
+    const float* xin_f; const bf16_t* xin_b; bf16_t* xb; float* ssq_out; const float* bias; float alpha;
     __device__ __forceinline__ void operator()(const f32x4 (&acc)[2][2][4][2], const Unit& u, int wr, int wc, int fr, int fq) const {
         const int row0 = u.pm * BM + wr * 64 + fr, col0 = u.pn * BM + wc * 32 + 8 * fq;
+        const size_t tb = (size_t)(u.pm * 8 + u.pn) * 65536 + wc * 32 + 8 * fq; const int rit0 = wr * 64 + fr;
         f32x4 bv[2][2];
 #pragma unroll
         for (int bj = 0; bj < 2; ++bj)
@@ -85,33 +96,50 @@
 #pragma unroll
         for (int ai = 0; ai < 2; ++ai)
 #pragma unroll
-            for (int m = 0; m < 4; ++m) { const int row = row0 + ai * HALF + m * 16; const size_t off = (size_t)row * XD + col0; float ss = 0.f;
+          for (int mh = 0; mh < 4 / NB; ++mh) {
+            f32x4 xv[NB][2][2]; u32x4 xw[NB][2];
+#pragma unroll
+            for (int mm = 0; mm < NB; ++mm)
+#pragma unroll
+                for (int bj = 0; bj < 2; ++bj) { const size_t off = (size_t)(row0 + ai * HALF + (NB * mh + mm) * 16) * XD + col0 + bj * HALF;
+                    if constexpr (F32IN) { xv[mm][bj][0] = *(const f32x4*)(xin_f + off); xv[mm][bj][1] = *(const f32x4*)(xin_f + off + 4); }
+                    else xw[mm][bj] = *(const u32x4*)(xin_b + tb + (size_t)(rit0 + ai * HALF + (NB * mh + mm) * 16) * BM + bj * HALF); }
+            asm volatile("" ::: "memory");
+#pragma unroll
+            for (int mm = 0; mm < NB; ++mm) { const int m = NB * mh + mm; const int row = row0 + ai * HALF + m * 16; const size_t off = (size_t)row * XD + col0; float ss = 0.f;
 #pragma unroll
                 for (int bj = 0; bj < 2; ++bj) {
-                    const f32x4 x0 = *(const f32x4*)(xin + off + bj * HALF), x1 = *(const f32x4*)(xin + off + bj * HALF + 4);
+                    f32x4 x0, x1; if constexpr (F32IN) { x0 = xv[mm][bj][0]; x1 = xv[mm][bj][1]; } else unpack8(xw[mm][bj], x0, x1);
                     const f32x4 v0 = x0 + acc[ai][bj][m][0] * alpha + bv[bj][0], v1 = x1 + acc[ai][bj][m][1] * alpha + bv[bj][1];
-                    *(f32x4*)(xout + off + bj * HALF) = v0; *(f32x4*)(xout + off + bj * HALF + 4) = v1;
-                    *(u32x4*)(xb + off + bj * HALF) = pack8(v0, v1);
+                    *(u32x4*)(xb + tb + (size_t)(rit0 + ai * HALF + m * 16) * BM + bj * HALF) = pack8(v0, v1);
                     ss += (v0[0] * v0[0] + v0[1] * v0[1]) + (v0[2] * v0[2] + v0[3] * v0[3]) + (v1[0] * v1[0] + v1[1] * v1[1]) + (v1[2] * v1[2] + v1[3] * v1[3]); }
                 ss += __shfl_xor(ss, 16); ss += __shfl_xor(ss, 32);
-                if (fq == 0) ssq_out[(size_t)row * 32 + u.pn * 4 + wc] = ss;
-                if (m & 1) asm volatile("" ::: "memory"); }
+                if (fq == 0) ssq_out[(size_t)row * 32 + u.pn * 4 + wc] = ss; }
+            asm volatile("" ::: "memory");
+          }
     }
 };
 struct EpiGelu {
     static constexpr bool PERM = true, AFTER_DRAIN = false;
-    bf16_t* Z; int ldz; const float* ssqp; float* vstat;
+    bf16_t* Z; int ldz; const float* ssqp; float* vstat; const PG8_LAS float* rsl;
     __device__ __forceinline__ void operator()(const f32x4 (&acc)[2][2][4][2], const Unit& u, int wr, int wc, int fr, int fq) const {
         const int row0 = u.pm * BM + wr * 64 + fr, col0 = u.pn * BM + wc * 32 + 8 * fq;
+        float rsv[2][4];
+#pragma unroll
+        for (int ai = 0; ai < 2; ++ai) {
+#pragma unroll
+            for (int m = 0; m < 4; ++m) rsv[ai][m] = tile_rstd(rsl, ssqp, row0 + ai * HALF + m * 16, fq);
+            asm volatile("" ::: "memory"); }
+        asm volatile("" ::: "memory");
 #pragma unroll
         for (int ai = 0; ai < 2; ++ai)
 #pragma unroll
-            for (int m = 0; m < 4; ++m) { const int row = row0 + ai * HALF + m * 16; const float rs = row_rstd(ssqp, row, fq); float s1 = 0.f, s2 = 0.f;
+            for (int m = 0; m < 4; ++m) { const int row = row0 + ai * HALF + m * 16; const float rs = rsv[ai][m]; float s1 = 0.f, s2 = 0.f;
 #pragma unroll
                 for (int bj = 0; bj < 2; ++bj) { f32x4 v0 = acc[ai][bj][m][0] * rs, v1 = acc[ai][bj][m][1] * rs;
                     const f32x2 a = gelu_pk((f32x2){v0[0], v0[1]}), b = gelu_pk((f32x2){v0[2], v0[3]}), c = gelu_pk((f32x2){v1[0], v1[1]}), d = gelu_pk((f32x2){v1[2], v1[3]});
                     v0 = (f32x4){a.x, a.y, b.x, b.y}; v1 = (f32x4){c.x, c.y, d.x, d.y};
-                    *(u32x4*)(Z + (size_t)row * ldz + col0 + bj * HALF) = pack8(v0, v1);
+                    *(u32x4*)(Z + (size_t)u.pm * 2097152 + (size_t)u.pn * 65536 + (size_t)(wr * 64 + fr + ai * HALF + m * 16) * BM + wc * 32 + 8 * fq + bj * HALF) = pack8(v0, v1);
                     s1 += ((v0[0] + v0[1]) + (v0[2] + v0[3])) + ((v1[0] + v1[1]) + (v1[2] + v1[3]));
                     s2 += (v0[0] * v0[0] + v0[1] * v0[1]) + (v0[2] * v0[2] + v0[3] * v0[3]) + (v1[0] * v1[0] + v1[1] * v1[1]) + (v1[2] * v1[2] + v1[3] * v1[3]); }
                 if (u.pn >= 16) { s1 += __shfl_xor(s1, 16); s1 += __shfl_xor(s1, 32); s2 += __shfl_xor(s2, 16); s2 += __shfl_xor(s2, 32);
@@ -120,7 +148,7 @@
 };
 struct EpiQKV {
     static constexpr bool PERM = true, AFTER_DRAIN = false;
-    bf16_t* O; int ldo; const float* ssqp; const float* bq; const float* bk; const float* bv;
+    bf16_t* O; int ldo; const float* ssqp; const float* bq; const float* bk; const float* bv; const PG8_LAS float* rsl;
     __device__ __forceinline__ void operator()(const f32x4 (&acc)[2][2][4][2], const Unit& u, int wr, int wc, int fr, int fq) const {
         const int row0 = u.pm * BM + wr * 64 + fr, cin = wc * 32 + 8 * fq, col0 = u.pn * BM + cin;
         const float* bp = bq ? (u.pn < 8 ? bq + u.pn * BM : (u.pn == 8 ? bk : bv)) + cin : nullptr;
@@ -130,36 +158,52 @@
 #pragma unroll
             for (int n = 0; n < 2; ++n) bvv[bj][n] = bp ? *(const f32x4*)(bp + bj * HALF + 4 * n) : (f32x4){0.f, 0.f, 0.f, 0.f};
 #pragma unroll
-        for (int ai = 0; ai < 2; ++ai)
-#pragma unroll
-            for (int m = 0; m < 4; ++m) { const int row = row0 + ai * HALF + m * 16; const float rs = ssqp ? row_rstd(ssqp, row, fq) : 1.0f;
+        for (int ai = 0; ai < 2; ++ai) {
+            float rsv[4];
+#pragma unroll
+            for (int m = 0; m < 4; ++m) rsv[m] = ssqp ? tile_rstd(rsl, ssqp, row0 + ai * HALF + m * 16, fq) : 1.0f;
+            asm volatile("" ::: "memory");
+#pragma unroll
+            for (int m = 0; m < 4; ++m) { const int row = row0 + ai * HALF + m * 16; const float rs = rsv[m];
 #pragma unroll
                 for (int bj = 0; bj < 2; ++bj) *(u32x4*)(O + (size_t)row * ldo + col0 + bj * HALF) = pack8(acc[ai][bj][m][0] * rs + bvv[bj][0], acc[ai][bj][m][1] * rs + bvv[bj][1]); }
+            asm volatile("" ::: "memory");
+        }
     }
 };
-struct EpiPLE {
+template <bool LAST> struct EpiPLE {
     static constexpr bool PERM = true, AFTER_DRAIN = false;
-    float* x; bf16_t* xb; float* ssq_out; const float* ssqp; const bf16_t* pj;
+    const bf16_t* xin_b; float* xout_f; bf16_t* xb; float* ssq_out; const float* ssqp; const bf16_t* pj; const PG8_LAS float* rsl;
     __device__ __forceinline__ void operator()(const f32x4 (&acc)[2][2][4][2], const Unit& u, int wr, int wc, int fr, int fq) const {
         const int row0 = u.pm * BM + wr * 64 + fr, col0 = u.pn * BM + wc * 32 + 8 * fq;
+        const size_t tb = (size_t)(u.pm * 8 + u.pn) * 65536 + wc * 32 + 8 * fq; const int rit0 = wr * 64 + fr;
 #pragma unroll
         for (int ai = 0; ai < 2; ++ai)
 #pragma unroll
-            for (int m = 0; m < 4; ++m) { const int row = row0 + ai * HALF + m * 16; const size_t off = (size_t)row * XD + col0; const float rs = row_rstd(ssqp, row, fq); float ss = 0.f;
-#pragma unroll
-                for (int bj = 0; bj < 2; ++bj) {
-                    const f32x4 x0 = *(const f32x4*)(x + off + bj * HALF), x1 = *(const f32x4*)(x + off + bj * HALF + 4);
-                    const u32x4 pw = *(const u32x4*)(pj + off + bj * HALF);
-                    const f32x4 p0 = (f32x4){bf_lo(pw.x), bf_hi(pw.x), bf_lo(pw.y), bf_hi(pw.y)}, p1 = (f32x4){bf_lo(pw.z), bf_hi(pw.z), bf_lo(pw.w), bf_hi(pw.w)};
-                    f32x4 v0, v1;
-#pragma unroll
-                    for (int e = 0; e < 4; ++e) { v0[e] = x0[e] + sigmoid_f(acc[ai][bj][m][0][e] * rs) * p0[e]; v1[e] = x1[e] + sigmoid_f(acc[ai][bj][m][1][e] * rs) * p1[e]; }
-                    *(f32x4*)(x + off + bj * HALF) = v0; *(f32x4*)(x + off + bj * HALF + 4) = v1;
-                    *(u32x4*)(xb + off + bj * HALF) = pack8(v0, v1);
-                    ss += (v0[0] * v0[0] + v0[1] * v0[1]) + (v0[2] * v0[2] + v0[3] * v0[3]) + (v1[0] * v1[0] + v1[1] * v1[1]) + (v1[2] * v1[2] + v1[3] * v1[3]); }
-                ss += __shfl_xor(ss, 16); ss += __shfl_xor(ss, 32);
-                if (fq == 0) ssq_out[(size_t)row * 32 + u.pn * 4 + wc] = ss;
-                if (m & 1) asm volatile("" ::: "memory"); }
+            for (int mh = 0; mh < 2; ++mh) {
+                float rsv[2];
+#pragma unroll
+                for (int mm = 0; mm < 2; ++mm) rsv[mm] = tile_rstd(rsl, ssqp, row0 + ai * HALF + (2 * mh + mm) * 16, fq);
+                u32x4 xw[2][2], pv[2][2];
+#pragma unroll
+                for (int mm = 0; mm < 2; ++mm)
+#pragma unroll
+                    for (int bj = 0; bj < 2; ++bj) { const size_t off = (size_t)(row0 + ai * HALF + (2 * mh + mm) * 16) * XD + col0 + bj * HALF; xw[mm][bj] = *(const u32x4*)(xin_b + tb + (size_t)(rit0 + ai * HALF + (2 * mh + mm) * 16) * BM + bj * HALF); pv[mm][bj] = *(const u32x4*)(pj + off); }
+                asm volatile("" ::: "memory");
+#pragma unroll
+                for (int mm = 0; mm < 2; ++mm) { const int m = 2 * mh + mm; const int row = row0 + ai * HALF + m * 16; const size_t off = (size_t)row * XD + col0; const float rs = rsv[mm]; float ss = 0.f;
+#pragma unroll
+                    for (int bj = 0; bj < 2; ++bj) { f32x4 x0, x1, p0, p1; unpack8(xw[mm][bj], x0, x1); unpack8(pv[mm][bj], p0, p1);
+                        f32x4 v0, v1;
+#pragma unroll
+                        for (int e = 0; e < 4; ++e) { v0[e] = x0[e] + sigmoid_f(acc[ai][bj][m][0][e] * rs) * p0[e]; v1[e] = x1[e] + sigmoid_f(acc[ai][bj][m][1][e] * rs) * p1[e]; }
+                        if constexpr (LAST) { *(f32x4*)(xout_f + off + bj * HALF) = v0; *(f32x4*)(xout_f + off + bj * HALF + 4) = v1; }
+                        else *(u32x4*)(xb + tb + (size_t)(rit0 + ai * HALF + m * 16) * BM + bj * HALF) = pack8(v0, v1);
+                        ss += (v0[0] * v0[0] + v0[1] * v0[1]) + (v0[2] * v0[2] + v0[3] * v0[3]) + (v1[0] * v1[0] + v1[1] * v1[1]) + (v1[2] * v1[2] + v1[3] * v1[3]); }
+                    ss += __shfl_xor(ss, 16); ss += __shfl_xor(ss, 32);
+                    if (fq == 0) ssq_out[(size_t)row * 32 + u.pn * 4 + wc] = ss; }
+                asm volatile("" ::: "memory");
+            }
     }
 };
 
@@ -173,7 +217,7 @@
         voffA[i] = (unsigned)(R * g.lda + C) * 2u; voffB[i] = (unsigned)(Rb * K + C) * 2u; }
     const size_t kstep = (size_t)(BK * 2);
     const size_t hstepA = (size_t)HALF * g.lda * 2, hstepB = (size_t)HALF * K * 2;
-    const size_t tstepA = 2 * hstepA, tstepB = 2 * hstepB;
+    const size_t tstepA = g.a_tstep ? g.a_tstep : 2 * hstepA, tstepB = 2 * hstepB;
     const unsigned ldsw = (unsigned)wid * 1024u;
     const int aoff = lds_byte(wr * 64 + fr, fq * 8), boff = lds_byte(wc * 32 + fr, fq * 8);
 #define PG8_SA(b, h) (((b) * 2 + (h)) * HTB)
@@ -220,9 +264,11 @@
         const char* nA = has_next ? (const char*)g.A + (size_t)nxt.pm * tstepA : cA; const char* nB = has_next ? (const char*)g.Bt + (size_t)nxt.pn * tstepB : cB;
         for (int t = 0; t < nt; t += 2) {
             const bool last = (t == nt - 2);
-            const char* a1 = cA + (size_t)(t + 1) * kstep;
-            const char* a2 = last ? nA : cA + (size_t)(t + 2) * kstep; const char* b2 = last ? nB : cB + (size_t)(t + 2) * kstep;
-            const char* a3 = a2 + kstep; const char* b3 = b2 + kstep;
+#define PG8_KOFFA(tt) (g.a_blk ? (size_t)((tt) >> g.a_sh) * (size_t)g.a_blk + (size_t)((tt) & ((1 << g.a_sh) - 1)) * kstep : (size_t)(tt) * kstep)
+            const char* a1 = cA + PG8_KOFFA(t + 1);
+            const char* a2 = last ? nA : cA + PG8_KOFFA(t + 2); const char* b2 = last ? nB : cB + (size_t)(t + 2) * kstep;
+            const char* a3 = last ? nA + kstep : cA + PG8_KOFFA(t + 3); const char* b3 = b2 + kstep;
+#undef PG8_KOFFA
             if (last && has_next) S.a_ready(nxt);
             if constexpr (SP2) {
             PG8_LDB(B0, 0, 0); PG8_LDB(B1, 0, 1); PG8_SCHED; PG8_LDA(At, 0, 0); PG8_STAGE(PG8_SA(1, 1), a1 + hstepA, voffA);
@@ -285,7 +331,7 @@
 #include <hip/hip_cooperative_groups.h>
 namespace cg = cooperative_groups;
 #ifndef MK_MULTI
-#define MK_MULTI 1
+#define MK_MULTI 0
 #endif
 #define LAS __attribute__((address_space(3)))
 typedef unsigned short bf16;
@@ -306,6 +352,8 @@
 constexpr size_t WS_WP = WS_WG + 2 * SZ_WG, SZ_WP = (size_t)D * PLE * 2;
 constexpr size_t WS_WIN = WS_WP + 2 * SZ_WP, WS_WOUT = WS_WIN + (size_t)2 * GW * D * 2, WS_WQKV = WS_WOUT + (size_t)D * GW * 2, WS_WO = WS_WQKV + (size_t)QKVW * D * 2, WS_END = WS_WO + (size_t)D * D * 2;
 constexpr int LDS_BYTES = 135168;
+constexpr int MISC_OFF = 131072;
+constexpr size_t WS_CTL = 0;
 
 __device__ __forceinline__ unsigned f2bf(float f) { unsigned u = __builtin_bit_cast(unsigned, f); return (u + 0x7fffu + ((u >> 16) & 1u)) >> 16; }
 __device__ __forceinline__ unsigned pk2(float lo, float hi) { return f2bf(lo) | (f2bf(hi) << 16); }
@@ -320,54 +368,84 @@
 
 struct Args { const float* in[30]; float* out; unsigned char* ws; float invf[8]; int lo, hi; };
 
-__device__ __forceinline__ void transpose_item(const float* W, int K, int N, bf16* WT, const float* gain, int mode, int row_off, LAS float* scr, int item, int lane) {
-    const int nblk = N / 32, kb = item / nblk, nb = item % nblk, k0 = 64 * kb, n0 = 32 * nb;
-#pragma unroll 8
-    for (int i = 0; i < 32; ++i) { const int kk = 2 * i + (lane >> 5); float v = W[(size_t)(k0 + kk) * N + n0 + (lane & 31)]; if (gain) v *= gain[k0 + kk]; scr[kk * 33 + (lane & 31)] = v; }
+struct CvDesc { const float* src; bf16* dst; const float* gain; int K, N, mode, off, r; };
+__device__ __forceinline__ void cv_load(const CvDesc& d, int lane, f32x4 (&v)[16], f32x4& g0, f32x4& g1) {
+    const int nblk = d.N / 64, kb = d.r / nblk, nb = d.r % nblk, k0 = 64 * kb, n0 = 64 * nb;
+    const int lk = lane >> 4, n4 = (lane & 15) * 4, c = lane & 7;
+#pragma unroll
+    for (int j = 0; j < 16; ++j) v[j] = __builtin_nontemporal_load((const f32x4*)(d.src + (size_t)(k0 + 4 * j + lk) * d.N + n0 + n4));
+    g0 = (f32x4){1.f, 1.f, 1.f, 1.f}; g1 = g0;
+    if (d.gain) { g0 = *(const f32x4*)(d.gain + k0 + 8 * c); g1 = *(const f32x4*)(d.gain + k0 + 8 * c + 4); }
+}
+__device__ __forceinline__ void cv_process(const CvDesc& d, int lane, const f32x4 (&v)[16], const f32x4& g0, const f32x4& g1, LAS float* scr) {
+    const int nblk = d.N / 64, kb = d.r / nblk, nb = d.r % nblk, k0 = 64 * kb, n0 = 64 * nb;
+    const int lk = lane >> 4, n4 = (lane & 15) * 4, c = lane & 7;
+#pragma unroll
+    for (int j = 0; j < 16; ++j) { const int k = 4 * j + lk; *(LAS f32x4*)(scr + k * 64 + (n4 ^ (8 * ((k >> 3) & 7)))) = v[j]; }
     LDS_WAIT(); asm volatile("" ::: "memory");
-    const int c = lane & 7;
-#pragma unroll
-    for (int j = 0; j < 4; ++j) { const int n = (lane >> 3) + 8 * j; const LAS float* s = scr + (8 * c) * 33 + n;
-        u32x4 o; o.x = pk2(s[0 * 33], s[1 * 33]); o.y = pk2(s[2 * 33], s[3 * 33]); o.z = pk2(s[4 * 33], s[5 * 33]); o.w = pk2(s[6 * 33], s[7 * 33]);
-        const int ng = n0 + n, drow = mode ? (((ng >> 7) << 8) + (ng & 127) + row_off) : (row_off + ng);
-        *(u32x4*)(WT + (size_t)drow * K + k0 + 8 * c) = o; }
+#pragma unroll
+    for (int j = 0; j < 8; ++j) { const int n = (lane >> 3) + 8 * j; const LAS float* s = scr + (8 * c) * 64 + (n ^ (8 * c));
+        u32x4 o; o.x = pk2(s[0 * 64] * g0[0], s[1 * 64] * g0[1]); o.y = pk2(s[2 * 64] * g0[2], s[3 * 64] * g0[3]); o.z = pk2(s[4 * 64] * g1[0], s[5 * 64] * g1[1]); o.w = pk2(s[6 * 64] * g1[2], s[7 * 64] * g1[3]);
+        const int ng = n0 + n, drow = d.mode ? (((ng >> 7) << 8) + (ng & 127) + d.off) : (d.off + ng);
+        *(u32x4*)(d.dst + (size_t)drow * d.K + k0 + 8 * c) = o; }
     LDS_WAIT(); asm volatile("" ::: "memory");
+}
+constexpr int CV_UP = (D / 64) * (FF / 64), CV_DN = (FF / 64) * (D / 64), CV_DD = (D / 64) * (D / 64), CV_PJ = (PLE / 64) * (D / 64), CV_IN = (D / 64) * (2 * GW / 64), CV_OUT = (GW / 64) * (D / 64), CV_KV = (D / 64) * (256 / 64);
+constexpr int CV_LAYER = 4 * CV_UP + 2 * CV_DN + CV_DD + CV_PJ;
+constexpr int CV_EARLY = CV_LAYER + 2 * CV_UP + CV_DN + CV_IN + CV_OUT + CV_DD + 2 * CV_KV;
+constexpr int CV_ALL = 2 * CV_LAYER + CV_IN + CV_OUT + 2 * CV_DD + 2 * CV_KV;
+__device__ __forceinline__ CvDesc cv_decode(const Args& a, int it) {
+    unsigned char* ws = a.ws;
+    int r = it; CvDesc d; d.src = nullptr; d.dst = nullptr; d.gain = nullptr; d.K = 64; d.N = 64; d.mode = 0; d.off = 0; d.r = 0; bool hit = false;
+#define JOB(CNT, SRC, KK, NN, DST, GAIN, MODE, OFF) if (!hit) { if (r < (CNT)) { d.src = (SRC); d.K = (KK); d.N = (NN); d.dst = (bf16*)(DST); d.gain = (GAIN); d.mode = (MODE); d.off = (OFF); d.r = r; hit = true; } else r -= (CNT); }
+#define FFN_JOBS(F, L, IW1, IW3, IW2, INORM) \
+    JOB(CV_UP, a.in[IW1] + (size_t)(L) * D * FF, D, FF, ws + WS_W13 + (size_t)((F) * 2 + (L)) * SZ_W13, a.in[INORM] + (L) * D, 1, 0) \
+    JOB(CV_UP, a.in[IW3] + (size_t)(L) * D * FF, D, FF, ws + WS_W13 + (size_t)((F) * 2 + (L)) * SZ_W13, a.in[INORM] + (L) * D, 1, 128) \
+    JOB(CV_DN, a.in[IW2] + (size_t)(L) * D * FF, FF, D, ws + WS_W2 + (size_t)((F) * 2 + (L)) * SZ_W2, nullptr, 0, 0)
+#define PLE_JOBS(L) \
+    JOB(CV_DD, a.in[12] + (size_t)(L) * D * D, D, D, ws + WS_WG + (size_t)(L) * SZ_WG, a.in[11] + (L) * D, 0, 0) \
+    JOB(CV_PJ, a.in[13] + (size_t)(L) * PLE * D, PLE, D, ws + WS_WP + (size_t)(L) * SZ_WP, nullptr, 0, 0)
+    FFN_JOBS(0, 0, 3, 4, 5, 2) FFN_JOBS(1, 0, 8, 9, 10, 7) PLE_JOBS(0)
+    FFN_JOBS(0, 1, 3, 4, 5, 2)
+    JOB(CV_IN, a.in[14], D, 2 * GW, ws + WS_WIN, a.in[6], 0, 0)
+    JOB(CV_OUT, a.in[19], GW, D, ws + WS_WOUT, nullptr, 0, 0)
+    JOB(CV_DD, a.in[20], D, D, ws + WS_WQKV, a.in[6] + D, 0, 0)
+    JOB(CV_KV, a.in[22], D, 256, ws + WS_WQKV, a.in[6] + D, 0, 2048)
+    JOB(CV_KV, a.in[24], D, 256, ws + WS_WQKV, a.in[6] + D, 0, 2304)
+    FFN_JOBS(1, 1, 8, 9, 10, 7) PLE_JOBS(1)
+    JOB(CV_DD, a.in[27], D, D, ws + WS_WO, nullptr, 0, 0)
+#undef PLE_JOBS
+#undef FFN_JOBS
+#undef JOB
+    return d;
+}
+__device__ __forceinline__ void convert_items(const Args& a, LAS unsigned char* lds, int first, int last, int worker, int nworkers) {
+    const int tid = threadIdx.x, lane = tid & 63, wave = tid >> 6;
+    LAS float* scr = (LAS float*)(lds + wave * 16384);
+    int it = first + worker; if (it >= last) return;
+    CvDesc d0 = cv_decode(a, it), d1 = d0; f32x4 va[16], vb[16], ga0, ga1, gb0, gb1;
+    cv_load(d0, lane, va, ga0, ga1);
+    for (;;) {
+        const int it1 = it + nworkers; const bool h1 = it1 < last;
+        if (h1) { d1 = cv_decode(a, it1); cv_load(d1, lane, vb, gb0, gb1); }
+        cv_process(d0, lane, va, ga0, ga1, scr);
+        if (!h1) break;
+        const int it2 = it1 + nworkers; const bool h2 = it2 < last;
+        if (h2) { d0 = cv_decode(a, it2); cv_load(d0, lane, va, ga0, ga1); }
+        cv_process(d1, lane, vb, gb0, gb1, scr);
+        if (!h2) break;
+        it = it2;
+    }
 }
 __device__ __forceinline__ void p0_prologue(const Args& a, LAS unsigned char* lds) {
     const int tid = threadIdx.x, lane = tid & 63, wave = tid >> 6, G = gridDim.x;
-    LAS float* scr = (LAS float*)(lds + wave * 16384);
     const int gw = blockIdx.x * 8 + wave, NGW = G * 8;
     unsigned char* ws = a.ws;
-    constexpr int I_UP = (D / 64) * (FF / 32), I_DN = (FF / 64) * (D / 32), I_DD = (D / 64) * (D / 32), I_PJ = (PLE / 64) * (D / 32), I_IN = (D / 64) * (2 * GW / 32), I_OUT = (GW / 64) * (D / 32), I_KV = (D / 64) * (256 / 32);
-    constexpr int I_LAYER = 4 * I_UP + 2 * I_DN + I_DD + I_PJ;
-    constexpr int NITEMS = 2 * I_LAYER + I_IN + I_OUT + 2 * I_DD + 2 * I_KV;
-    for (int it = gw; it < NITEMS; it += NGW) {
-        int r = it; const float* src = nullptr; int K = 0, N = 0; bf16* dst = nullptr; const float* gain = nullptr; int mode = 0, off = 0; bool hit = false;
-#define JOB(CNT, SRC, KK, NN, DST, GAIN, MODE, OFF) if (!hit) { if (r < (CNT)) { src = (SRC); K = (KK); N = (NN); dst = (bf16*)(DST); gain = (GAIN); mode = (MODE); off = (OFF); hit = true; } else r -= (CNT); }
-        if (r < 2 * I_LAYER) { const int l = r / I_LAYER; r -= l * I_LAYER;
-            JOB(I_UP, a.in[3] + (size_t)l * D * FF, D, FF, ws + WS_W13 + (size_t)(0 * 2 + l) * SZ_W13, a.in[2] + l * D, 1, 0)
-            JOB(I_UP, a.in[4] + (size_t)l * D * FF, D, FF, ws + WS_W13 + (size_t)(0 * 2 + l) * SZ_W13, a.in[2] + l * D, 1, 128)
-            JOB(I_DN, a.in[5] + (size_t)l * D * FF, FF, D, ws + WS_W2 + (size_t)(0 * 2 + l) * SZ_W2, nullptr, 0, 0)
-            JOB(I_UP, a.in[8] + (size_t)l * D * FF, D, FF, ws + WS_W13 + (size_t)(1 * 2 + l) * SZ_W13, a.in[7] + l * D, 1, 0)
-            JOB(I_UP, a.in[9] + (size_t)l * D * FF, D, FF, ws + WS_W13 + (size_t)(1 * 2 + l) * SZ_W13, a.in[7] + l * D, 1, 128)
-            JOB(I_DN, a.in[10] + (size_t)l * D * FF, FF, D, ws + WS_W2 + (size_t)(1 * 2 + l) * SZ_W2, nullptr, 0, 0)
-            JOB(I_DD, a.in[12] + (size_t)l * D * D, D, D, ws + WS_WG + (size_t)l * SZ_WG, a.in[11] + l * D, 0, 0)
-            JOB(I_PJ, a.in[13] + (size_t)l * PLE * D, PLE, D, ws + WS_WP + (size_t)l * SZ_WP, nullptr, 0, 0)
-        } else { r -= 2 * I_LAYER;
-            JOB(I_IN, a.in[14], D, 2 * GW, ws + WS_WIN, a.in[6], 0, 0)
-            JOB(I_OUT, a.in[19], GW, D, ws + WS_WOUT, nullptr, 0, 0)
-            JOB(I_DD, a.in[20], D, D, ws + WS_WQKV, a.in[6] + D, 0, 0)
-            JOB(I_KV, a.in[22], D, 256, ws + WS_WQKV, a.in[6] + D, 0, 2048)
-            JOB(I_KV, a.in[24], D, 256, ws + WS_WQKV, a.in[6] + D, 0, 2304)
-            JOB(I_DD, a.in[27], D, D, ws + WS_WO, nullptr, 0, 0)
-        }
-#undef JOB
-        if (hit) transpose_item(src, K, N, dst, gain, mode, off, scr, r, lane);
-    }
+    convert_items(a, lds, 0, CV_ALL, gw, NGW);
     { const float* x = a.in[0]; bf16* xb = (bf16*)(ws + WS_XB0); float* ss0 = (float*)(ws + WS_SS0);
-      for (int m = gw; m < M; m += NGW) { const f32x4* xr = (const f32x4*)(x + (size_t)m * D) + lane; u32x2* o8 = (u32x2*)(xb + (size_t)m * D) + lane; float s = 0.f;
-#pragma unroll
-          for (int j = 0; j < 8; ++j) { const f32x4 v = xr[64 * j]; s += (v[0] * v[0] + v[1] * v[1]) + (v[2] * v[2] + v[3] * v[3]); u32x2 w; w.x = pk2(v[0], v[1]); w.y = pk2(v[2], v[3]); o8[64 * j] = w; }
+      for (int m = gw; m < M; m += NGW) { const f32x4* xr = (const f32x4*)(x + (size_t)m * D) + lane; u32x2* o8 = (u32x2*)(xb + (size_t)(m >> 8) * 8 * 65536 + (size_t)(m & 255) * 256) + lane; float s = 0.f;
+#pragma unroll
+          for (int j = 0; j < 8; ++j) { const f32x4 v = __builtin_nontemporal_load(xr + 64 * j); s += (v[0] * v[0] + v[1] * v[1]) + (v[2] * v[2] + v[3] * v[3]); u32x2 w; w.x = pk2(v[0], v[1]); w.y = pk2(v[2], v[3]); o8[(size_t)j * (65536 / 4)] = w; }
           s = wave_sum(s); if (lane < 32) ss0[(size_t)m * 32 + lane] = lane == 0 ? s : 0.f; } }
     { const float* p = a.in[1]; bf16* pb = (bf16*)(ws + WS_PB); const size_t n8 = (size_t)2 * M * PLE / 8;
       for (size_t i = (size_t)blockIdx.x * 512 + tid; i < n8; i += (size_t)G * 512) { const f32x4 v0 = *(const f32x4*)(p + i * 8), v1 = *(const f32x4*)(p + i * 8 + 4);
@@ -380,7 +458,95 @@
 
 __device__ __forceinline__ s16x4 tr_read(const LAS bf16* p) { return __builtin_bit_cast(s16x4, __builtin_amdgcn_ds_read_tr16_b64_v4i16((LAS s16x4*)p)); }
 
-__device__ __forceinline__ void spatial_phase(LAS unsigned char* lds, bf16* Z, const float* vstat, const float* lng, const float* lnb, const float* wsp, const float* bsp) {
+#define XB_TMO      128
+#define XB_XCNT(j)  (256  + 64 * (j))
+#define XB_XSUB(j)  (1280 + 64 * (j))
+#define XB_XGEN(j)  (2304 + 64 * (j))
+#define XB_TOP      3328
+#define XB_TOPGEN   3392
+#define XCD_BAR_WORDS 3456
+#define XB_SPIN_CAP (1u << 18)
+
+__device__ __forceinline__ unsigned xb_ld(unsigned* p)              { return __hip_atomic_load(p, __ATOMIC_RELAXED, __HIP_MEMORY_SCOPE_AGENT); }
+__device__ __forceinline__ unsigned xb_add(unsigned* p, unsigned v) { return __hip_atomic_fetch_add(p, v, __ATOMIC_RELAXED, __HIP_MEMORY_SCOPE_AGENT); }
+__device__ __forceinline__ unsigned xb_xcc_id() { return (unsigned)__builtin_amdgcn_s_getreg((3 << 11) | 20) & 0xFu; }
+#define XB_SPIN(cond, bar) do { unsigned _sp = 0; while (cond) { __builtin_amdgcn_s_sleep(1); \
+    if ((++_sp & 255u) == 0u) { if (xb_ld(&(bar)[XB_TMO])) break; if (_sp > XB_SPIN_CAP) { atomicAdd(&(bar)[XB_TMO], 1u); break; } } } } while (0)
+
+struct XcdBarrier {
+    unsigned* bar; unsigned x;
+    volatile LAS unsigned* st;
+};
+
+__device__ __forceinline__ XcdBarrier xcd_barrier_post(unsigned* bar, volatile LAS unsigned* st) {
+    XcdBarrier b; b.bar = bar; b.x = xb_xcc_id(); b.st = st;
+    if (threadIdx.x == 0) (void)xb_add(&bar[XB_XCNT(b.x)], 1u);
+    return b;
+}
+__device__ __forceinline__ void xcd_barrier_complete(unsigned* bar, unsigned x, unsigned& nloc, unsigned& nx) {
+    const unsigned G = gridDim.x * gridDim.y * gridDim.z;
+    unsigned sum, cnt, mine, sp = 0u;
+    for (;;) {
+        sum = 0u; cnt = 0u; mine = 0u;
+#pragma unroll
+        for (unsigned j = 0; j < 16; ++j) { const unsigned c = xb_ld(&bar[XB_XCNT(j)]); sum += c; cnt += (c > 0u) ? 1u : 0u; mine = (j == x) ? c : mine; }
+        if (sum == G) break;
+        __builtin_amdgcn_s_sleep(1);
+        if ((++sp & 255u) == 0u) { if (xb_ld(&bar[XB_TMO])) break; if (sp > XB_SPIN_CAP) { atomicAdd(&bar[XB_TMO], 1u); break; } }
+    }
+    nloc = mine > 0u ? mine : 1u; nx = cnt > 0u ? cnt : 1u;
+}
+
+__device__ __forceinline__ void xcd_barrier(const XcdBarrier& b) {
+    asm volatile("s_waitcnt vmcnt(0)" ::: "memory");
+    __syncthreads();
+    if (threadIdx.x == 0) {
+        unsigned* bar = b.bar;
+        __builtin_amdgcn_s_waitcnt(0);
+        unsigned nloc = b.st[0], nx = b.st[1];
+        if (nloc == 0u) { xcd_barrier_complete(bar, b.x, nloc, nx); b.st[0] = nloc; b.st[1] = nx; }
+        const unsigned old = xb_add(&bar[XB_XSUB(b.x)], 1u);
+        const unsigned gen = old / nloc;
+        if (old + 1u == (gen + 1u) * nloc) {
+            __builtin_amdgcn_fence(__ATOMIC_RELEASE, "agent");
+            asm volatile("s_waitcnt vmcnt(0)" ::: "memory");
+            const unsigned og = xb_add(&bar[XB_TOP], 1u);
+            const unsigned tg = og / nx;
+            if (og + 1u == (tg + 1u) * nx) xb_add(&bar[XB_TOPGEN], 1u);
+            else XB_SPIN(xb_ld(&bar[XB_TOPGEN]) == tg, bar);
+            __builtin_amdgcn_fence(__ATOMIC_ACQUIRE, "agent");
+            xb_add(&bar[XB_XGEN(b.x)], 1u);
+            asm volatile("s_waitcnt vmcnt(0)" ::: "memory");
+        } else {
+            XB_SPIN(xb_ld(&bar[XB_XGEN(b.x)]) == gen, bar);
+            __builtin_amdgcn_fence(__ATOMIC_ACQUIRE, "agent");
+            asm volatile("s_waitcnt vmcnt(0)" ::: "memory");
+        }
+    }
+    __syncthreads();
+}
+
+constexpr size_t ARENA_E = (size_t)(4u << 20) / 2;
+struct Team { bool on, same; int pm, j; unsigned* cnt; unsigned* tmo; };
+__device__ __forceinline__ bool team_mode() { return gridDim.x == 256; }
+__device__ __forceinline__ int my_pm() { const int c = blockIdx.x; return 8 * (c & 7) + ((c >> 3) & 7); }
+__device__ __forceinline__ size_t panel_adj(int pm, int ld) { return team_mode() ? (size_t)pm * (ARENA_E - (size_t)256 * ld) : 0; }
+__device__ __forceinline__ size_t arena_adj(int ld) { return panel_adj(my_pm(), ld); }
+__device__ __forceinline__ size_t h_pstride() { return team_mode() ? ARENA_E : (size_t)(FF / 128) * 32768; }
+__device__ __forceinline__ void team_barrier(const Team& T) {
+    asm volatile("s_waitcnt vmcnt(0)" ::: "memory");
+    __syncthreads();
+    if (threadIdx.x == 0) {
+        __builtin_amdgcn_s_waitcnt(0);
+        if (!T.same) { __builtin_amdgcn_fence(__ATOMIC_RELEASE, "agent"); asm volatile("s_waitcnt vmcnt(0)" ::: "memory"); }
+        const unsigned old = xb_add(T.cnt, 1u), target = (old / 4u + 1u) * 4u;
+        XB_SPIN(xb_ld(T.cnt) < target, T.tmo);
+        __builtin_amdgcn_fence(__ATOMIC_ACQUIRE, "agent");
+        asm volatile("s_waitcnt vmcnt(0)" ::: "memory");
+    }
+    __syncthreads();
+}
+__device__ __forceinline__ void spatial_phase(LAS unsigned char* lds, const bf16* Z, bf16* GT, const float* vstat, const float* lng, const float* lnb, const float* wsp, const float* bsp) {
     const int tid = threadIdx.x, lane = tid & 63, wid = tid >> 6, fr = lane & 15, fq = lane >> 4, q4 = (lane & 15) >> 2, p4 = lane & 3;
     constexpr int WP = 136, VP = 272;
     LAS bf16* Wl = (LAS bf16*)lds;
@@ -388,28 +554,43 @@
     LAS float* MU = (LAS float*)(lds + 128 * WP * 2 + 128 * VP * 2);
     LAS float* RS = MU + 128;
     const int th = wid >> 2, cq = wid & 3;
-    for (int idx = blockIdx.x; idx < (M / 128) * 16; idx += gridDim.x) {
-        const int chunk = idx >> 4, g = idx & 15; const size_t rowb = (size_t)chunk * 128;
-        { const int row = tid >> 2, qq = tid & 3; const f32x4* sp = (const f32x4*)(vstat + ((rowb + row) * 64 + qq * 16) * 2); float s1 = 0.f, s2 = 0.f;
-#pragma unroll
-          for (int j = 0; j < 8; ++j) { const f32x4 v = sp[j]; s1 += v[0] + v[2]; s2 += v[1] + v[3]; }
+    const int NUNIT = (M / 128) * 16;
+    if ((int)blockIdx.x >= NUNIT) return;
+    int g = -1; const int c8 = (tid & 31) * 8; int ch = 0;
+    f32x4 g0, g1, b0, b1; float bsv[4];
+#define SP_STAGE_G(GG) do { g = (GG); ch = g * 256 + c8; const float* wg_ = wsp + (size_t)g * 128 * 128; \
+        _Pragma("unroll") for (int j = 0; j < 8; ++j) { const int e = tid + 512 * j, t = e >> 5, s4 = (e & 31) * 4; f32x4 v = *(const f32x4*)(wg_ + t * 128 + s4); \
+            _Pragma("unroll") for (int k = 0; k < 4; ++k) if (s4 + k > t) v[k] = 0.f; \
+            u32x2 w; w.x = pk2(v[0], v[1]); w.y = pk2(v[2], v[3]); *(LAS u32x2*)(Wl + t * WP + s4) = w; } \
+        g0 = *(const f32x4*)(lng + ch); g1 = *(const f32x4*)(lng + ch + 4); b0 = *(const f32x4*)(lnb + ch); b1 = *(const f32x4*)(lnb + ch + 4); \
+        _Pragma("unroll") for (int tt = 0; tt < 4; ++tt) bsv[tt] = bsp[g * 128 + th * 64 + tt * 16 + fr]; } while (0)
+    for (int idx = blockIdx.x; idx < NUNIT; idx += gridDim.x) {
+        const int chunk = idx >> 4; const size_t rowb = (size_t)chunk * 128;
+        const size_t zpan = (size_t)(chunk >> 1) * 2097152; const int zrow = (chunk & 1) * 128;
+        if ((idx & 15) != g) SP_STAGE_G(idx & 15);
+        u32x4 vw[8]; float s1 = 0.f, s2 = 0.f;
+        { const int row = tid >> 2, qq = tid & 3; const f32x4* sp = (const f32x4*)(vstat + ((rowb + row) * 64 + qq * 16) * 2);
+          f32x4 sv[8];
+#pragma unroll
+          for (int j = 0; j < 8; ++j) sv[j] = sp[j];
+#pragma unroll
+          for (int j = 0; j < 8; ++j) vw[j] = *(const u32x4*)(Z + zpan + (size_t)(16 + g) * 65536 + (size_t)(zrow + (tid >> 5) + 16 * j) * 256 + c8);
+#pragma unroll
+          for (int j = 0; j < 8; ++j) { s1 += sv[j][0] + sv[j][2]; s2 += sv[j][1] + sv[j][3]; }
           s1 += __shfl_xor(s1, 1); s1 += __shfl_xor(s1, 2); s2 += __shfl_xor(s2, 1); s2 += __shfl_xor(s2, 2);
           const float mean = s1 * (1.0f / GW), var = fmaxf(s2 * (1.0f / GW) - mean * mean, 0.f);
           if (qq == 0) { MU[row] = mean; RS[row] = __builtin_amdgcn_rsqf(var + 1e-5f); } }
-        { const float* wg = wsp + (size_t)g * 128 * 128;
-#pragma unroll
-          for (int j = 0; j < 8; ++j) { const int e = tid + 512 * j, t = e >> 5, s4 = (e & 31) * 4; f32x4 v = *(const f32x4*)(wg + t * 128 + s4);
-#pragma unroll
-              for (int k = 0; k < 4; ++k) if (s4 + k > t) v[k] = 0.f;
-              u32x2 w; w.x = pk2(v[0], v[1]); w.y = pk2(v[2], v[3]); *(LAS u32x2*)(Wl + t * WP + s4) = w; } }
         __syncthreads();
-        { const int c8 = (tid & 31) * 8; const int ch = g * 256 + c8;
-          const f32x4 g0 = *(const f32x4*)(lng + ch), g1 = *(const f32x4*)(lng + ch + 4), b0 = *(const f32x4*)(lnb + ch), b1 = *(const f32x4*)(lnb + ch + 4);
-#pragma unroll
-          for (int j = 0; j < 8; ++j) { const int s = (tid >> 5) + 16 * j; const u32x4 w = *(const u32x4*)(Z + (rowb + s) * (2 * GW) + GW + ch); const float mu = MU[s], rs = RS[s];
-              f32x4 v0 = (f32x4){bflo(w.x), bfhi(w.x), bflo(w.y), bfhi(w.y)}, v1 = (f32x4){bflo(w.z), bfhi(w.z), bflo(w.w), bfhi(w.w)};
-              v0 = (v0 - mu) * rs * g0 + b0; v1 = (v1 - mu) * rs * g1 + b1;
-              u32x4 o; o.x = pk2(v0[0], v0[1]); o.y = pk2(v0[2], v0[3]); o.z = pk2(v1[0], v1[1]); o.w = pk2(v1[2], v1[3]); *(LAS u32x4*)(Vl + s * VP + c8) = o; } }
+#pragma unroll
+        for (int j = 0; j < 8; ++j) { const int sr = (tid >> 5) + 16 * j; const u32x4 w = vw[j]; const float mu = MU[sr], rs = RS[sr];
+            f32x4 v0 = (f32x4){bflo(w.x), bfhi(w.x), bflo(w.y), bfhi(w.y)}, v1 = (f32x4){bflo(w.z), bfhi(w.z), bflo(w.w), bfhi(w.w)};
+            v0 = (v0 - mu) * rs * g0 + b0; v1 = (v1 - mu) * rs * g1 + b1;
+            u32x4 o; o.x = pk2(v0[0], v0[1]); o.y = pk2(v0[2], v0[3]); o.z = pk2(v1[0], v1[1]); o.w = pk2(v1[2], v1[3]); *(LAS u32x4*)(Vl + sr * VP + c8) = o; }
+        u32x2 uw[4][4];
+#pragma unroll
+        for (int tt = 0; tt < 4; ++tt)
+#pragma unroll
+            for (int ct = 0; ct < 4; ++ct) uw[tt][ct] = *(const u32x2*)(Z + zpan + (size_t)g * 65536 + (size_t)(zrow + th * 64 + tt * 16 + fr) * 256 + cq * 64 + ct * 16 + 4 * fq);
         __syncthreads();
         f32x4 acc[4][4];
 #pragma unroll
@@ -430,52 +611,60 @@
                 for (int tt = 0; tt < 4; ++tt) acc[ct][tt] = __builtin_amdgcn_mfma_f32_16x16x32_bf16(vf[ct], wf[tt], acc[ct][tt], 0, 0, 0);
         }
 #pragma unroll
-        for (int tt = 0; tt < 4; ++tt) { const int t = th * 64 + tt * 16 + fr; const float bsv = bsp[g * 128 + t];
-#pragma unroll
-            for (int ct = 0; ct < 4; ++ct) { bf16* up = Z + (rowb + t) * (2 * GW) + g * 256 + cq * 64 + ct * 16 + 4 * fq; const u32x2 w = *(const u32x2*)up;
-                u32x2 o; o.x = pk2(bflo(w.x) * (acc[ct][tt][0] + bsv), bfhi(w.x) * (acc[ct][tt][1] + bsv)); o.y = pk2(bflo(w.y) * (acc[ct][tt][2] + bsv), bfhi(w.y) * (acc[ct][tt][3] + bsv)); *(u32x2*)up = o; } }
+        for (int tt = 0; tt < 4; ++tt) { const int t = th * 64 + tt * 16 + fr; const float bv_ = bsv[tt];
+#pragma unroll
+            for (int ct = 0; ct < 4; ++ct) { const u32x2 w = uw[tt][ct]; bf16* up = GT + zpan + (size_t)g * 65536 + (size_t)(zrow + t) * 256 + cq * 64 + ct * 16 + 4 * fq;
+                u32x2 o; o.x = pk2(bflo(w.x) * (acc[ct][tt][0] + bv_), bfhi(w.x) * (acc[ct][tt][1] + bv_)); o.y = pk2(bflo(w.y) * (acc[ct][tt][2] + bv_), bfhi(w.y) * (acc[ct][tt][3] + bv_)); *(u32x2*)up = o; } }
         __syncthreads();
     }
+#undef SP_STAGE_G
 }
 
 __device__ __forceinline__ void attn_phase(LAS unsigned char* lds, const bf16* QKV, bf16* O, const float* rope, const float* sinks) {
+    const size_t adjq = team_mode() ? ARENA_E - (size_t)256 * QKVW : 0, adjo = team_mode() ? ARENA_E - (size_t)256 * D : 0;
     const int tid = threadIdx.x, lane = tid & 63, wid = tid >> 6, fr = lane & 15, fq = lane >> 4, q4 = (lane & 15) >> 2, p4 = lane & 3;
     constexpr int KP = 72;
     LAS bf16* Kl = (LAS bf16*)lds;
     LAS bf16* Vl = (LAS bf16*)(lds + 272 * KP * 2);
-    const int NB = SEQ / 128;
-    for (int idx = blockIdx.x; idx < BATCH * NB * NKV; idx += gridDim.x) {
+    constexpr int NB = SEQ / 128, NU = BATCH * NB * NKV;
+    const int r = tid >> 1, half = tid & 1;
+    if (tid < 32) {
+#pragma unroll
+        for (int c = 0; c < 4; ++c) { *(LAS u32x4*)(Kl + (256 + r) * KP + half * 32 + 8 * c) = (u32x4){0u, 0u, 0u, 0u}; *(LAS u32x4*)(Vl + (256 + r) * KP + half * 32 + 8 * c) = (u32x4){0u, 0u, 0u, 0u}; } }
+    u32x4 kw[4], vw[4]; f32x4 kr[4];
+#define ATT_LOAD_KV(IDX) do { const int kh_ = (IDX) & 3, nb_ = ((IDX) >> 2) % NB, b_ = (IDX) / (4 * NB); const int pos_ = (nb_ - 1) * 128 + r; \
+        if (pos_ >= 0) { const size_t krow_ = (size_t)b_ * SEQ + pos_; const bf16* kp_ = QKV + krow_ * QKVW + (krow_ >> 8) * adjq + 2048 + kh_ * 64 + half * 32; \
+            _Pragma("unroll") for (int c = 0; c < 4; ++c) { kw[c] = *(const u32x4*)(kp_ + 8 * c); vw[c] = *(const u32x4*)(kp_ + 256 + 8 * c); } \
+            const f32x4* rp_ = (const f32x4*)(rope + (size_t)pos_ * 16); _Pragma("unroll") for (int c = 0; c < 4; ++c) kr[c] = rp_[c]; \
+        } else { _Pragma("unroll") for (int c = 0; c < 4; ++c) { kw[c] = (u32x4){0u, 0u, 0u, 0u}; vw[c] = (u32x4){0u, 0u, 0u, 0u}; kr[c] = (f32x4){1.f, 0.f, 1.f, 0.f}; } } } while (0)
+    int idx = blockIdx.x;
+    if (idx < NU) ATT_LOAD_KV(idx);
+    while (idx < NU) {
         const int kh = idx & 3, nb = (idx >> 2) % NB, b = idx / (4 * NB);
-        { const int r = tid >> 1, half = tid & 1; const int pos = (nb - 1) * 128 + r;
-          u32x4 kw[4], vw[4];
-          if (pos >= 0) { const bf16* kp = QKV + ((size_t)b * SEQ + pos) * QKVW + 2048 + kh * 64 + half * 32;
-#pragma unroll
-              for (int c = 0; c < 4; ++c) { kw[c] = *(const u32x4*)(kp + 8 * c); vw[c] = *(const u32x4*)(kp + 256 + 8 * c); }
-              if (half == 0) { const f32x4* rp = (const f32x4*)(rope + (size_t)pos * 16);
-                  const f32x4 r0 = rp[0], r1 = rp[1], r2 = rp[2], r3 = rp[3];
-                  const float cs[8] = {r0[0], r0[2], r1[0], r1[2], r2[0], r2[2], r3[0], r3[2]}, sn[8] = {r0[1], r0[3], r1[1], r1[3], r2[1], r2[3], r3[1], r3[3]};
-                  float x1[8], x2[8];
-#pragma unroll
-                  for (int e = 0; e < 4; ++e) { x1[2 * e] = bflo(kw[0][e]); x1[2 * e + 1] = bfhi(kw[0][e]); x2[2 * e] = bflo(kw[1][e]); x2[2 * e + 1] = bfhi(kw[1][e]); }
-#pragma unroll
-                  for (int e = 0; e < 4; ++e) { kw[0][e] = pk2(x1[2 * e] * cs[2 * e] - x2[2 * e] * sn[2 * e], x1[2 * e + 1] * cs[2 * e + 1] - x2[2 * e + 1] * sn[2 * e + 1]);
-                                                kw[1][e] = pk2(x2[2 * e] * cs[2 * e] + x1[2 * e] * sn[2 * e], x2[2 * e + 1] * cs[2 * e + 1] + x1[2 * e + 1] * sn[2 * e + 1]); } }
-          } else {
-#pragma unroll
-              for (int c = 0; c < 4; ++c) { kw[c] = (u32x4){0u, 0u, 0u, 0u}; vw[c] = (u32x4){0u, 0u, 0u, 0u}; } }
-#pragma unroll
-          for (int c = 0; c < 4; ++c) { *(LAS u32x4*)(Kl + r * KP + half * 32 + 8 * c) = kw[c]; *(LAS u32x4*)(Vl + r * KP + half * 32 + 8 * c) = vw[c]; }
-          if (tid < 32) {
-#pragma unroll
-              for (int c = 0; c < 4; ++c) { *(LAS u32x4*)(Kl + (256 + r) * KP + half * 32 + 8 * c) = (u32x4){0u, 0u, 0u, 0u}; *(LAS u32x4*)(Vl + (256 + r) * KP + half * 32 + 8 * c) = (u32x4){0u, 0u, 0u, 0u}; } } }
+        { if (half == 0) {
+              const float cs[8] = {kr[0][0], kr[0][2], kr[1][0], kr[1][2], kr[2][0], kr[2][2], kr[3][0], kr[3][2]}, sn[8] = {kr[0][1], kr[0][3], kr[1][1], kr[1][3], kr[2][1], kr[2][3], kr[3][1], kr[3][3]};
+              float x1[8], x2[8];
+#pragma unroll
+              for (int e = 0; e < 4; ++e) { x1[2 * e] = bflo(kw[0][e]); x1[2 * e + 1] = bfhi(kw[0][e]); x2[2 * e] = bflo(kw[1][e]); x2[2 * e + 1] = bfhi(kw[1][e]); }
+#pragma unroll
+              for (int e = 0; e < 4; ++e) { kw[0][e] = pk2(x1[2 * e] * cs[2 * e] - x2[2 * e] * sn[2 * e], x1[2 * e + 1] * cs[2 * e + 1] - x2[2 * e + 1] * sn[2 * e + 1]);
+                                            kw[1][e] = pk2(x2[2 * e] * cs[2 * e] + x1[2 * e] * sn[2 * e], x2[2 * e + 1] * cs[2 * e + 1] + x1[2 * e + 1] * sn[2 * e + 1]); } }
+#pragma unroll
+          for (int c = 0; c < 4; ++c) { *(LAS u32x4*)(Kl + r * KP + half * 32 + 8 * c) = kw[c]; *(LAS u32x4*)(Vl + r * KP + half * 32 + 8 * c) = vw[c]; } }
         __syncthreads();
+        const int nidx = idx + gridDim.x;
+        if (nidx < NU) ATT_LOAD_KV(nidx);
         const int qh = kh * 8 + wid; const float sink = sinks[qh];
+        const size_t qrow0 = (size_t)b * SEQ + nb * 128 + fr;
+        u32x4 qw0, qw1; f32x4 qr[4];
+#define ATT_LOAD_Q(A) do { const size_t qrw_ = qrow0 + (A) * 16; const bf16* qp_ = QKV + qrw_ * QKVW + (qrw_ >> 8) * adjq + qh * 64 + fq * 8; qw0 = *(const u32x4*)qp_; qw1 = *(const u32x4*)(qp_ + 32); \
+        const f32x4* rp_ = (const f32x4*)(rope + (size_t)(nb * 128 + (A) * 16 + fr) * 16); _Pragma("unroll") for (int c = 0; c < 4; ++c) qr[c] = rp_[c]; } while (0)
+        ATT_LOAD_Q(0);
         for (int a = 0; a < 8; ++a) {
-            const int qi = a * 16 + fr, qpos_abs = nb * 128 + qi; const size_t qrow = (size_t)b * SEQ + qpos_abs;
+            const int qi = a * 16 + fr; const size_t qrow = qrow0 + a * 16;
             bf16x8 qf[2];
-            { const bf16* qp = QKV + qrow * QKVW + qh * 64 + fq * 8; u32x4 w0 = *(const u32x4*)qp; const u32x4 w1 = *(const u32x4*)(qp + 32);
-              const f32x4* rp = (const f32x4*)(rope + (size_t)qpos_abs * 16); const f32x4 r0 = rp[0], r1 = rp[1], r2 = rp[2], r3 = rp[3];
-              const float cs[8] = {r0[0], r0[2], r1[0], r1[2], r2[0], r2[2], r3[0], r3[2]}, sn[8] = {r0[1], r0[3], r1[1], r1[3], r2[1], r2[3], r3[1], r3[3]};
+            { u32x4 w0 = qw0; const u32x4 w1 = qw1;
+              const float cs[8] = {qr[0][0], qr[0][2], qr[1][0], qr[1][2], qr[2][0], qr[2][2], qr[3][0], qr[3][2]}, sn[8] = {qr[0][1], qr[0][3], qr[1][1], qr[1][3], qr[2][1], qr[2][3], qr[3][1], qr[3][3]};
               u32x4 pw; pw.x = __shfl_xor(w0.x, 16); pw.y = __shfl_xor(w0.y, 16); pw.z = __shfl_xor(w0.z, 16); pw.w = __shfl_xor(w0.w, 16);
               const float sg = fq == 0 ? -1.f : 1.f;
               u32x4 rw;
@@ -484,6 +673,7 @@
                   rw[e] = pk2(xa * cs[2 * e] + sg * pa * sn[2 * e], xb * cs[2 * e + 1] + sg * pb * sn[2 * e + 1]); }
               if (fq < 2) w0 = rw;
               qf[0] = __builtin_bit_cast(bf16x8, w0); qf[1] = __builtin_bit_cast(bf16x8, w1); }
+            if (a < 7) ATT_LOAD_Q(a + 1);
             f32x4 sc[10];
 #pragma unroll
             for (int j = 0; j < 10; ++j) { const LAS bf16* kp = Kl + ((a + j) * 16 + fr) * KP + fq * 8;
@@ -496,7 +686,7 @@
             for (int j = 0; j < 10; ++j)
 #pragma unroll
                 for (int e = 0; e < 4; ++e) { const int kpos = (a + j) * 16 + 4 * fq + e; const bool valid = (kpos <= qpos) && (kpos > qpos - 128) && (nb > 0 || kpos >= 128);
-                    const float s = valid ? sc[j][e] * 0.125f : -INFINITY; sc[j][e] = s; mx = fmaxf(mx, s); }
+                    const float sv = valid ? sc[j][e] * 0.125f : -INFINITY; sc[j][e] = sv; mx = fmaxf(mx, sv); }
             mx = fmaxf(mx, __shfl_xor(mx, 16)); mx = fmaxf(mx, __shfl_xor(mx, 32)); mx = fmaxf(mx, sink);
             float l = 0.f;
 #pragma unroll
@@ -518,17 +708,21 @@
                     const bf16x8 vf = (bf16x8){lo[0], lo[1], lo[2], lo[3], hi[0], hi[1], hi[2], hi[3]};
                     oacc[c] = __builtin_amdgcn_mfma_f32_16x16x32_bf16(vf, pf, oacc[c], 0, 0, 0); }
             }
-            bf16* op = O + qrow * D + qh * 64 + 4 * fq;
+            bf16* op = O + qrow * D + (qrow >> 8) * adjo + qh * 64 + 4 * fq;
 #pragma unroll
             for (int c = 0; c < 4; ++c) { u32x2 w; w.x = pk2(oacc[c][0] * rl, oacc[c][1] * rl); w.y = pk2(oacc[c][2] * rl, oacc[c][3] * rl); *(u32x2*)(op + 16 * c) = w; }
         }
         __syncthreads();
-    }
-}
-
-__device__ __forceinline__ void final_phase(float* x, const float* ssq, const float* gn) {
+        idx = nidx;
+    }
+#undef ATT_LOAD_KV
+#undef ATT_LOAD_Q
+}
+
+__device__ __forceinline__ void final_phase(float* x, const float* ssq, const float* gn, bool team) {
     const int tid = threadIdx.x, lane = tid & 63, wave = tid >> 6; const int gw = blockIdx.x * 8 + wave, NGW = gridDim.x * 8;
-    for (int m = gw; m < M; m += NGW) { float s = ssq[(size_t)m * 32 + (lane & 31)];
+    const int mbeg = team ? my_pm() * 256 + (int)(blockIdx.x >> 6) * 64 + wave : gw, mend = team ? my_pm() * 256 + (int)(blockIdx.x >> 6) * 64 + 64 : M, mstep = team ? 8 : NGW;
+    for (int m = mbeg; m < mend; m += mstep) { float s = ssq[(size_t)m * 32 + (lane & 31)];
 #pragma unroll
         for (int o = 1; o < 32; o <<= 1) s += __shfl_xor(s, o);
         const float rs = __builtin_amdgcn_rsqf(s * (1.0f / D) + 1e-6f); f32x4* xr = (f32x4*)(x + (size_t)m * D) + lane; const f32x4* gr = (const f32x4*)gn + lane;
@@ -536,86 +730,121 @@
         for (int j = 0; j < 8; ++j) xr[64 * j] = xr[64 * j] * rs * gr[64 * j]; }
 }
 
+__device__ __forceinline__ const LAS float* stage_rstd(LAS unsigned char* lds, const float* ssqp, int N) {
+    if (gridDim.x != 256) return nullptr;
+    pg8::StaticOrder S; S.init(M, N, 256, blockIdx.x); pg8::Unit u; if (!S.next(0, u)) return nullptr;
+    LAS float* RS = (LAS float*)(lds + 131072 + 2048);
+    const int t = threadIdx.x;
+    if (t < 256) { const f32x4* p = (const f32x4*)(ssqp + (size_t)(u.pm * 256 + t) * 32); float sm = 0.f;
+#pragma unroll
+        for (int j = 0; j < 8; ++j) { const f32x4 v = p[j]; sm += (v[0] + v[1]) + (v[2] + v[3]); }
+        RS[t] = __builtin_amdgcn_rsqf(sm * (1.0f / D) + 1e-6f); }
+    __syncthreads();
+    return RS;
+}
 #define IN(k) (lo <= (k) && (k) < hi)
-#define SEAM(k) do { if (IN(k) && IN((k) + 1)) cg::this_grid().sync(); } while (0)
+#define SEAM(k) do { if (IN(k) && IN((k) + 1)) xcd_barrier(bar); } while (0)
+#define SEAM_T(k) do { if (IN(k) && IN((k) + 1)) { if (T.on) team_barrier(T); else xcd_barrier(bar); } } while (0)
 template <int F, int L> __device__ __forceinline__ void ph_ffn_up(const Args& a, LAS unsigned char* lds) {
     unsigned char* ws = a.ws;
-    pg8::Gemm g{(const bf16*)(ws + WS_XB0), (const bf16*)(ws + WS_W13 + (size_t)(F * 2 + L) * SZ_W13), M, 2 * FF, D, D}; pg8::StaticOrder S; S.init(M, 2 * FF, gridDim.x, blockIdx.x);
-    pg8::EpiSwiGLU E{(bf16*)(ws + WS_BIG), FF, (const float*)(ws + WS_SS0)};
+    pg8::Gemm g{(const bf16*)(ws + WS_XB0), (const bf16*)(ws + WS_W13 + (size_t)(F * 2 + L) * SZ_W13), M, 2 * FF, D, 256, (size_t)256 * D * 2, 131072, 2}; pg8::StaticOrder S; S.init(M, 2 * FF, gridDim.x, blockIdx.x);
+    pg8::EpiSwiGLU E{(bf16*)(ws + WS_BIG), h_pstride(), (const float*)(ws + WS_SS0), stage_rstd(lds, (const float*)(ws + WS_SS0), 2 * FF)};
     pg8::gemm_phase<pg8::EpiSwiGLU, pg8::StaticOrder, true, true>(lds, g, S, E);
 }
-template <int L> __device__ __forceinline__ void ph_ple_proj(const Args& a, LAS unsigned char* lds) {
+template <int L> __device__ __forceinline__ void ph_ple_proj(const Args& a, LAS unsigned char* lds, int nvirt = 1) {
     unsigned char* ws = a.ws;
-    pg8::Gemm g{(const bf16*)(ws + WS_PB) + (size_t)L * M * PLE, (const bf16*)(ws + WS_WP + (size_t)L * SZ_WP), M, D, PLE, PLE}; pg8::StaticOrder S; S.init(M, D, gridDim.x, blockIdx.x);
-    pg8::EpiQKV E{(bf16*)(ws + WS_PJ), D, nullptr, nullptr, nullptr, nullptr};
-    pg8::gemm_phase<pg8::EpiQKV, pg8::StaticOrder, true, true>(lds, g, S, E);
+    pg8::Gemm g{(const bf16*)(ws + WS_PB) + (size_t)L * M * PLE, (const bf16*)(ws + WS_WP + (size_t)L * SZ_WP), M, D, PLE, PLE};
+    pg8::EpiQKV E{(bf16*)(ws + WS_PJ), D, nullptr, nullptr, nullptr, nullptr, nullptr};
+    for (int v = 0; v < nvirt; ++v) { pg8::StaticOrder S; S.init(M, D, gridDim.x, (int)blockIdx.x - 128 * v);
+        pg8::gemm_phase<pg8::EpiQKV, pg8::StaticOrder, true, true>(lds, g, S, E); }
 }
 template <int F, int L> __device__ __forceinline__ void ph_ffn_down(const Args& a, LAS unsigned char* lds) {
     unsigned char* ws = a.ws;
-    pg8::Gemm g{(const bf16*)(ws + WS_BIG), (const bf16*)(ws + WS_W2 + (size_t)(F * 2 + L) * SZ_W2), M, D, FF, FF}; pg8::StaticOrder S; S.init(M, D, gridDim.x, blockIdx.x);
-    pg8::EpiResid E{(F == 0 && L == 0) ? a.in[0] : a.out, a.out, (bf16*)(ws + WS_XB1), (float*)(ws + WS_SS1), nullptr, 0.5f};
-    pg8::gemm_phase<pg8::EpiResid, pg8::StaticOrder, true, true>(lds, g, S, E);
+    pg8::Gemm g{(const bf16*)(ws + WS_BIG), (const bf16*)(ws + WS_W2 + (size_t)(F * 2 + L) * SZ_W2), M, D, FF, 128, h_pstride() * 2, 65536, 1}; pg8::StaticOrder S; S.init(M, D, gridDim.x, blockIdx.x);
+    constexpr bool FIRST = (F == 0 && L == 0);
+    pg8::EpiResid<FIRST> E{a.in[0], (const bf16*)(ws + WS_XB0), (bf16*)(ws + WS_XB1), (float*)(ws + WS_SS1), nullptr, 0.5f};
+    pg8::gemm_phase<pg8::EpiResid<FIRST>, pg8::StaticOrder, true, true>(lds, g, S, E);
 }
 template <int L> __device__ __forceinline__ void ph_mix_out(const Args& a, LAS unsigned char* lds) {
     unsigned char* ws = a.ws;
-    pg8::Gemm g = (L == 0) ? pg8::Gemm{(const bf16*)(ws + WS_BIG), (const bf16*)(ws + WS_WOUT), M, D, GW, 2 * GW}
-                           : pg8::Gemm{(const bf16*)(ws + WS_BIG) + (size_t)M * QKVW, (const bf16*)(ws + WS_WO), M, D, D, D};
+    pg8::Gemm g = (L == 0) ? pg8::Gemm{(const bf16*)(ws + WS_BIG), (const bf16*)(ws + WS_WOUT), M, D, GW, 256, (size_t)4 << 20, 131072, 2}
+                           : pg8::Gemm{(const bf16*)(ws + WS_BIG) + (team_mode() ? (size_t)256 * QKVW + arena_adj(D) : (size_t)M * QKVW), (const bf16*)(ws + WS_WO), M, D, D, D};
     pg8::StaticOrder S; S.init(M, D, gridDim.x, blockIdx.x);
-    pg8::EpiResid E{a.out, a.out, (bf16*)(ws + WS_XB0), (float*)(ws + WS_SS0), L == 0 ? nullptr : a.in[28], 1.0f};
-    pg8::gemm_phase<pg8::EpiResid, pg8::StaticOrder, true, true>(lds, g, S, E);
-}
-template <int L> __device__ __forceinline__ void ph_mix_in(const Args& a, LAS unsigned char* lds) {
+    pg8::EpiResid<false> E{nullptr, (const bf16*)(ws + WS_XB1), (bf16*)(ws + WS_XB0), (float*)(ws + WS_SS0), L == 0 ? nullptr : a.in[28], 1.0f};
+    pg8::gemm_phase<pg8::EpiResid<false>, pg8::StaticOrder, true, true>(lds, g, S, E);
+}
+template <int L> __device__ __forceinline__ void ph_mix_in(const Args& a, LAS unsigned char* lds, bool pp_here) {
     unsigned char* ws = a.ws;
     if constexpr (L == 0) {
-        pg8::Gemm g{(const bf16*)(ws + WS_XB1), (const bf16*)(ws + WS_WIN), M, 2 * GW, D, D}; pg8::StaticOrder S; S.init(M, 2 * GW, gridDim.x, blockIdx.x);
-        pg8::EpiGelu E{(bf16*)(ws + WS_BIG), 2 * GW, (const float*)(ws + WS_SS1), (float*)(ws + WS_VSTAT)};
+        pg8::Gemm g{(const bf16*)(ws + WS_XB1), (const bf16*)(ws + WS_WIN), M, 2 * GW, D, 256, (size_t)256 * D * 2, 131072, 2}; pg8::StaticOrder S; S.init(M, 2 * GW, gridDim.x, blockIdx.x);
+        pg8::EpiGelu E{(bf16*)(ws + WS_BIG), 2 * GW, (const float*)(ws + WS_SS1), (float*)(ws + WS_VSTAT), stage_rstd(lds, (const float*)(ws + WS_SS1), 2 * GW)};
         pg8::gemm_phase<pg8::EpiGelu, pg8::StaticOrder, true, true>(lds, g, S, E);
     } else {
-        pg8::Gemm g{(const bf16*)(ws + WS_XB1), (const bf16*)(ws + WS_WQKV), M, QKVW, D, D}; pg8::StaticOrder S; S.init(M, QKVW, gridDim.x, blockIdx.x);
-        pg8::EpiQKV E{(bf16*)(ws + WS_BIG), QKVW, (const float*)(ws + WS_SS1), a.in[21], a.in[23], a.in[25]};
+        pg8::Gemm g{(const bf16*)(ws + WS_XB1), (const bf16*)(ws + WS_WQKV), M, QKVW, D, 256, (size_t)256 * D * 2, 131072, 2}; pg8::StaticOrder S; S.init(M, QKVW, gridDim.x, blockIdx.x);
+        pg8::EpiQKV E{(bf16*)(ws + WS_BIG) + arena_adj(QKVW), QKVW, (const float*)(ws + WS_SS1), a.in[21], a.in[23], a.in[25], stage_rstd(lds, (const float*)(ws + WS_SS1), QKVW)};
         pg8::gemm_phase<pg8::EpiQKV, pg8::StaticOrder, true, true>(lds, g, S, E);
+        if (pp_here && blockIdx.x >= 128) ph_ple_proj<L>(a, lds, 2);
     }
 }
 template <int L> __device__ __forceinline__ void ph_ple_gate(const Args& a, LAS unsigned char* lds) {
     unsigned char* ws = a.ws;
-    pg8::Gemm g{(const bf16*)(ws + WS_XB1), (const bf16*)(ws + WS_WG + (size_t)L * SZ_WG), M, D, D, D}; pg8::StaticOrder S; S.init(M, D, gridDim.x, blockIdx.x);
-    pg8::EpiPLE E{a.out, (bf16*)(ws + WS_XB0), (float*)(ws + WS_SS0), (const float*)(ws + WS_SS1), (const bf16*)(ws + WS_PJ)};
-    pg8::gemm_phase<pg8::EpiPLE, pg8::StaticOrder, true, true>(lds, g, S, E);
-}
-template <int L> __device__ __forceinline__ void layer(const Args& a, LAS unsigned char* lds, const int lo, const int hi) {
+    pg8::Gemm g{(const bf16*)(ws + WS_XB1), (const bf16*)(ws + WS_WG + (size_t)L * SZ_WG), M, D, D, 256, (size_t)256 * D * 2, 131072, 2}; pg8::StaticOrder S; S.init(M, D, gridDim.x, blockIdx.x);
+    pg8::EpiPLE<(L == 1)> E{(const bf16*)(ws + WS_XB1), a.out, (bf16*)(ws + WS_XB0), (float*)(ws + WS_SS0), (const float*)(ws + WS_SS1), (const bf16*)(ws + WS_PJ), stage_rstd(lds, (const float*)(ws + WS_SS1), D)};
+    pg8::gemm_phase<pg8::EpiPLE<(L == 1)>, pg8::StaticOrder, true, true>(lds, g, S, E);
+}
+template <int L> __device__ __forceinline__ void layer(const Args& a, LAS unsigned char* lds, const int lo, const int hi, const XcdBarrier& bar, const Team& T) {
     constexpr int P = 1 + 8 * L; unsigned char* ws = a.ws;
     if (IN(P + 0)) ph_ffn_up<0, L>(a, lds);
-    SEAM(P + 0);
+    SEAM_T(P + 0);
     if (IN(P + 1)) ph_ffn_down<0, L>(a, lds);
-    SEAM(P + 1);
-    if (IN(P + 2)) ph_mix_in<L>(a, lds);
+    SEAM_T(P + 1);
+    const bool pp_in_qkv = (L == 1) && T.on;
+    if (IN(P + 2)) ph_mix_in<L>(a, lds, pp_in_qkv);
     SEAM(P + 2);
     if (IN(P + 3)) {
-        if constexpr (L == 0) spatial_phase(lds, (bf16*)(ws + WS_BIG), (const float*)(ws + WS_VSTAT), a.in[15], a.in[16], a.in[17], a.in[18]);
-        else attn_phase(lds, (const bf16*)(ws + WS_BIG), (bf16*)(ws + WS_BIG) + (size_t)M * QKVW, (const float*)(ws + WS_ROPE), a.in[26]);
+        if constexpr (L == 0) spatial_phase(lds, (const bf16*)(ws + WS_BIG), (bf16*)(ws + WS_BIG), (const float*)(ws + WS_VSTAT), a.in[15], a.in[16], a.in[17], a.in[18]);
+        else attn_phase(lds, (const bf16*)(ws + WS_BIG), (bf16*)(ws + WS_BIG) + (team_mode() ? (size_t)256 * QKVW : (size_t)M * QKVW), (const float*)(ws + WS_ROPE), a.in[26]);
     }
     SEAM(P + 3);
     if (IN(P + 4)) ph_mix_out<L>(a, lds);
-    SEAM(P + 4);
-    if (IN(P + 5)) { ph_ffn_up<1, L>(a, lds); ph_ple_proj<L>(a, lds); }
-    SEAM(P + 5);
+    SEAM_T(P + 4);
+    if (IN(P + 5)) { ph_ffn_up<1, L>(a, lds); if (!pp_in_qkv) ph_ple_proj<L>(a, lds); }
+    SEAM_T(P + 5);
     if (IN(P + 6)) ph_ffn_down<1, L>(a, lds);
-    SEAM(P + 6);
+    SEAM_T(P + 6);
     if (IN(P + 7)) ph_ple_gate<L>(a, lds);
-    SEAM(P + 7);
+    SEAM_T(P + 7);
 }
 __global__ void __launch_bounds__(512, 2) mega_fwd(Args a) {
     extern __shared__ __attribute__((aligned(16))) unsigned char lds_raw[];
     LAS unsigned char* lds = (LAS unsigned char*)lds_raw;
     const int lo = a.lo, hi = a.hi;
-    if (IN(0)) p0_prologue(a, lds);
-    SEAM(0);
-    layer<0>(a, lds, lo, hi);
-    layer<1>(a, lds, lo, hi);
-    if (IN(NPHASE - 1)) final_phase(a.out, (const float*)(a.ws + WS_SS0), a.in[29]);
+    unsigned* barw = (unsigned*)(a.ws + WS_CTL);
+    volatile LAS unsigned* MISC = (volatile LAS unsigned*)(lds + MISC_OFF);
+    if (threadIdx.x < 16) MISC[threadIdx.x] = 0u;
+    if (IN(0)) {
+        if (blockIdx.x == 0) for (int i = threadIdx.x; i < 8192; i += 512) __hip_atomic_store(barw + i, 0u, __ATOMIC_RELAXED, __HIP_MEMORY_SCOPE_AGENT);
+        if (threadIdx.x == 0) __hip_atomic_store(barw + 8192 + blockIdx.x, xb_xcc_id() + 1u, __ATOMIC_RELAXED, __HIP_MEMORY_SCOPE_AGENT);
+        p0_prologue(a, lds);
+    }
+    __syncthreads();
+    XcdBarrier bar; bar.bar = barw; bar.x = 0; bar.st = nullptr;
+    Team T; T.on = false; T.same = false; T.pm = my_pm(); T.j = blockIdx.x >> 6; T.cnt = barw + 4096 + 64 * T.pm; T.tmo = barw;
+    if (IN(0) && IN(1)) { cg::this_grid().sync(); bar = xcd_barrier_post(barw, MISC + 8);
+        if (team_mode() && lo == 0 && hi == NPHASE) {
+            if (threadIdx.x == 0) { const unsigned me = xb_xcc_id() + 1u; bool sm = true;
+#pragma unroll
+                for (int j = 0; j < 4; ++j) sm = sm && (xb_ld(barw + 8192 + (blockIdx.x & 63) + 64 * j) == me);
+                MISC[12] = sm ? 1u : 0u; }
+            __syncthreads();
+            T.on = true; T.same = MISC[12] != 0u; } }
+    layer<0>(a, lds, lo, hi, bar, T);
+    layer<1>(a, lds, lo, hi, bar, T);
+    if (IN(NPHASE - 1)) final_phase(a.out, (const float*)(a.ws + WS_SS0), a.in[29], T.on);
 }
 #undef IN
 #undef SEAM
+#undef SEAM_T
 
 extern "C" void kernel_launch(void* const* d_in, const int* in_sizes, int n_in, void* d_out, int out_size, void* d_ws, size_t ws_size, hipStream_t stream) {
     static int grid = 0;
```

Measured after the change: 5.564 ms. 1.2x faster.
